# Kernel optimization log

Measured on AMD Instinct MI355X. Metric: run time of the kernel, lower is better.

## Reference

```python
"""Hybrid parallel-head-group backbone block for a latent diffusion / flow-matching generator.

Inputs:
  x      (BATCH, SEQ, D_MODEL)      noisy latent tokens (flattened grid, row = t // GRID_W, col = t % GRID_W)
  c      (BATCH, D_MODEL)           per-sample conditioning vector (timestep + pooled condition)
  ctx    (BATCH, CTX_LEN, D_MODEL)  context tokens (un-noised prefix of the same trunk)
  c_ctx  (D_MODEL,)                 learned conditioning vector used for context tokens
  per-layer weights stacked on a leading DEPTH axis.
Output:
  (BATCH, SEQ, D_MODEL) latent stream after DEPTH layers and a final RMSNorm.

Each layer: adaLN-modulated RMSNorm -> one combined input projection whose columns are split among
three parallel head groups [bidirectional mLSTM | chunked spatial-gating MLP | Conformer conv module]
-> concatenation -> one output projection -> gated residual; then adaLN-modulated RMSNorm -> SwiGLU FFN
-> gated residual. Context tokens share all weights, are modulated by c_ctx, and only read context;
the latent mLSTM scans start from the final context scan states of their direction.
"""
import math
import jax, jax.numpy as jnp
from jax import lax
import numpy as np

D_MODEL = 1024
BATCH = 16
SEQ = 2048
DEPTH = 2

CTX_LEN = 256
GRID_W = 64
EPS = 1e-6

MLSTM_HEADS = 4
MLSTM_HEAD_DIM = D_MODEL // 8
MLSTM_WIDTH = MLSTM_HEADS * MLSTM_HEAD_DIM
MLSTM_CHUNK = 128
FORGET_BIAS = 4.0
SGU_GROUPS = 4
SGU_WIDTH = D_MODEL // 4
SGU_CHUNK = 128
CONV_WIDTH = D_MODEL // 4
CONV_K = 31

MIX_WIDTH = MLSTM_WIDTH + SGU_WIDTH + CONV_WIDTH
FFN_HIDDEN = int(math.ceil(8 * D_MODEL / 3 / 256)) * 256

Q_OFF = 0
K_OFF = MLSTM_WIDTH
V_OFF = 2 * MLSTM_WIDTH
O_OFF = 3 * MLSTM_WIDTH
GATE_OFF = 4 * MLSTM_WIDTH
SGU_OFF = GATE_OFF + 4 * MLSTM_HEADS
CONV_OFF = SGU_OFF + 2 * SGU_WIDTH
IN_COLS = CONV_OFF + 2 * CONV_WIDTH


def rmsnorm(t, g):
    t32 = t.astype(jnp.float32)
    y = t32 * lax.rsqrt(jnp.mean(t32 * t32, axis=-1, keepdims=True) + EPS)
    return (y * g).astype(t.dtype)


def layernorm(t, g, b):
    t32 = t.astype(jnp.float32)
    mu = jnp.mean(t32, axis=-1, keepdims=True)
    d = t32 - mu
    var = jnp.mean(d * d, axis=-1, keepdims=True)
    return (d * lax.rsqrt(var + EPS) * g + b).astype(t.dtype)


def swiglu(h, w_gu, w_down):
    gate, up = jnp.split(h @ w_gu, 2, axis=-1)
    return (jax.nn.silu(gate) * up) @ w_down


def mlstm_inputs(p):
    B, L, _ = p.shape
    def heads(t):
        return t.reshape(B, L, MLSTM_HEADS, MLSTM_HEAD_DIM).transpose(0, 2, 1, 3).astype(jnp.float32)
    q = heads(p[..., Q_OFF:K_OFF])
    k = heads(p[..., K_OFF:V_OFF]) * (MLSTM_HEAD_DIM ** -0.5)
    v = heads(p[..., V_OFF:O_OFF])
    g = p[..., GATE_OFF:SGU_OFF].astype(jnp.float32).reshape(B, L, 4, MLSTM_HEADS).transpose(2, 0, 3, 1)
    gates = (g[0], jax.nn.log_sigmoid(g[1]), g[2], jax.nn.log_sigmoid(g[3]))
    return q, k, v, gates


def zero_state(batch):
    return (jnp.zeros((batch, MLSTM_HEADS, MLSTM_HEAD_DIM, MLSTM_HEAD_DIM), jnp.float32),
            jnp.zeros((batch, MLSTM_HEADS, MLSTM_HEAD_DIM), jnp.float32),
            jnp.zeros((batch, MLSTM_HEADS), jnp.float32))


def mlstm_scan(q, k, v, logi, logf, state, with_output):
    '''One-directional stabilised mLSTM in chunkwise-parallel form.
    q, k, v: (B, H, L, d); logi (exponential input gate pre-activation), logf (log sigmoid forget): (B, H, L).
    state = (C~ (B,H,dk,dv), n~ (B,H,dk), m (B,H)), with C = C~ exp(m).
    h_t = (C_t q_t) / max(|n_t . q_t|, 1) evaluated in stabilised form.'''
    B, H, L, d = q.shape
    nc = L // MLSTM_CHUNK
    def to_chunks(t):
        t = t.reshape((B, H, nc, MLSTM_CHUNK) + t.shape[3:])
        return jnp.moveaxis(t, 2, 0)
    xs = tuple(to_chunks(t) for t in (q, k, v, logi, logf))
    order = jnp.tril(jnp.ones((MLSTM_CHUNK, MLSTM_CHUNK), bool))

    def step(carry, inp):
        C, n, m = carry
        qc, kc, vc, ic, fc = inp
        b = jnp.cumsum(fc, axis=-1)
        b_last = b[..., -1]
        w_log = b_last[..., None] - b + ic
        m_new = jnp.maximum(b_last + m, jnp.max(w_log, axis=-1))
        decay = jnp.exp(b_last + m - m_new)
        ks = kc * jnp.exp(w_log - m_new[..., None])[..., None]
        C_new = decay[..., None, None] * C + jnp.einsum('bhsk,bhsv->bhkv', ks, vc)
        n_new = decay[..., None] * n + jnp.sum(ks, axis=2)
        if not with_output:
            return (C_new, n_new, m_new), None
        a = b + m[..., None]
        Dlog = b[..., :, None] - b[..., None, :] + ic[..., None, :]
        Dlog = jnp.where(order, Dlog, -jnp.inf)
        m_t = jnp.maximum(a, jnp.max(Dlog, axis=-1))
        w_inter = jnp.exp(a - m_t)
        s = jnp.einsum('bhtk,bhsk->bhts', qc, kc) * jnp.exp(Dlog - m_t[..., None])
        num = w_inter[..., None] * jnp.einsum('bhtk,bhkv->bhtv', qc, C) + jnp.einsum('bhts,bhsv->bhtv', s, vc)
        den = w_inter * jnp.einsum('bhtk,bhk->bht', qc, n) + jnp.sum(s, axis=-1)
        h = num / jnp.maximum(jnp.abs(den), jnp.exp(-m_t))[..., None]
        return (C_new, n_new, m_new), h

    state, hs = lax.scan(step, state, xs)
    if not with_output:
        return None, state
    h = jnp.moveaxis(hs, 0, 2).reshape(B, H, L, d)
    return h, state


def _flip(t):
    return jnp.flip(t, axis=2)


def mlstm_bidir(q, k, v, gates, init_f, init_b, with_output):
    logi_f, logf_f, logi_b, logf_b = gates
    h_f, st_f = mlstm_scan(q, k, v, logi_f, logf_f, init_f, with_output)
    h_b, st_b = mlstm_scan(_flip(q), _flip(k), _flip(v), _flip(logi_b), _flip(logf_b), init_b, with_output)
    h = h_f + _flip(h_b) if with_output else None
    return h, st_f, st_b


def mlstm_post(h, o_pre, g):
    B, H, L, d = h.shape
    h = h * lax.rsqrt(jnp.mean(h * h, axis=-1, keepdims=True) + EPS)
    h = h.transpose(0, 2, 1, 3).reshape(B, L, H * d) * g
    return (h * jax.nn.sigmoid(o_pre.astype(jnp.float32))).astype(o_pre.dtype)


def chunk_sgu(z, ln_g, ln_b, w_s, b_s):
    z = jax.nn.gelu(z)
    u, v = jnp.split(z, 2, axis=-1)
    v = layernorm(v, ln_g, ln_b)
    B, L, C = v.shape
    vg = v.reshape(B, L // SGU_CHUNK, SGU_CHUNK, SGU_GROUPS, C // SGU_GROUPS)
    mixed = jnp.einsum('gpq,bnqgc->bnpgc', w_s, vg) + b_s.T[:, :, None]
    return u * mixed.reshape(B, L, C)


def dwconv1d(y, w, b):
    kw, ch = w.shape
    out = lax.conv_general_dilated(y, w.reshape(kw, 1, ch).astype(y.dtype), window_strides=(1,),
                                   padding=[(kw // 2, kw // 2)], dimension_numbers=('NWC', 'WIO', 'NWC'),
                                   feature_group_count=ch)
    return out + b


def axial_dwconv(y, w, b):
    B, L, C = y.shape
    rows = L // GRID_W
    half = C // 2
    yr = dwconv1d(y[..., :half].reshape(B * rows, GRID_W, half), w[:, :half], b[:half]).reshape(B, L, half)
    yc = y[..., half:].reshape(B, rows, GRID_W, half).transpose(0, 2, 1, 3).reshape(B * GRID_W, rows, half)
    yc = dwconv1d(yc, w[:, half:], b[half:]).reshape(B, GRID_W, rows, half).transpose(0, 2, 1, 3).reshape(B, L, half)
    return jnp.concatenate([yr, yc], axis=-1)


def conformer_conv(z, w_dw, b_dw, ln_g, ln_b, grid):
    a, g = jnp.split(z, 2, axis=-1)
    y = a * jax.nn.sigmoid(g)
    y = axial_dwconv(y, w_dw, b_dw) if grid else dwconv1d(y, w_dw, b_dw)
    return jax.nn.silu(layernorm(y, ln_g, ln_b))


def mix_groups(p, h_mlstm, mlstm_g, sgu_ln_g, sgu_ln_b, sgu_w, sgu_b, conv_w, conv_b, conv_ln_g, conv_ln_b, grid):
    y_a = mlstm_post(h_mlstm, p[..., O_OFF:GATE_OFF], mlstm_g)
    y_b = chunk_sgu(p[..., SGU_OFF:CONV_OFF], sgu_ln_g, sgu_ln_b, sgu_w, sgu_b)
    y_c = conformer_conv(p[..., CONV_OFF:IN_COLS], conv_w, conv_b, conv_ln_g, conv_ln_b, grid)
    return jnp.concatenate([y_a, y_b, y_c], axis=-1)


def setup_inputs(seed: int = 0) -> dict:
    key = jax.random.key(seed)
    ks = jax.random.split(key, 24)
    def nrm(k, shape, scale):
        return jax.random.normal(k, shape, jnp.float32) * scale
    fb = np.zeros((IN_COLS,), np.float32)
    fb[GATE_OFF + MLSTM_HEADS:GATE_OFF + 2 * MLSTM_HEADS] = FORGET_BIAS
    fb[GATE_OFF + 3 * MLSTM_HEADS:GATE_OFF + 4 * MLSTM_HEADS] = FORGET_BIAS
    return {
        'x': nrm(ks[0], (BATCH, SEQ, D_MODEL), 1.0),
        'c': nrm(ks[1], (BATCH, D_MODEL), 1.0),
        'ctx': nrm(ks[2], (BATCH, CTX_LEN, D_MODEL), 1.0),
        'c_ctx': nrm(ks[3], (D_MODEL,), 1.0),
        'w_mod': nrm(ks[4], (DEPTH, D_MODEL, 6 * D_MODEL), 0.5 * D_MODEL ** -0.5),
        'b_mod': nrm(ks[5], (DEPTH, 6 * D_MODEL), 0.02),
        'norm1_g': 1.0 + nrm(ks[6], (DEPTH, D_MODEL), 0.02),
        'w_in': nrm(ks[7], (DEPTH, D_MODEL, IN_COLS), D_MODEL ** -0.5),
        'b_in': nrm(ks[8], (DEPTH, IN_COLS), 0.02) + jnp.asarray(fb),
        'mlstm_g': 1.0 + nrm(ks[9], (DEPTH, MLSTM_WIDTH), 0.02),
        'sgu_ln_g': 1.0 + nrm(ks[10], (DEPTH, SGU_WIDTH), 0.02),
        'sgu_ln_b': nrm(ks[11], (DEPTH, SGU_WIDTH), 0.02),
        'sgu_w': nrm(ks[12], (DEPTH, SGU_GROUPS, SGU_CHUNK, SGU_CHUNK), SGU_CHUNK ** -0.5),
        'sgu_b': nrm(ks[13], (DEPTH, SGU_GROUPS, SGU_CHUNK), 0.02),
        'conv_w': nrm(ks[14], (DEPTH, CONV_K, CONV_WIDTH), CONV_K ** -0.5),
        'conv_b': nrm(ks[15], (DEPTH, CONV_WIDTH), 0.02),
        'conv_ln_g': 1.0 + nrm(ks[16], (DEPTH, CONV_WIDTH), 0.02),
        'conv_ln_b': nrm(ks[17], (DEPTH, CONV_WIDTH), 0.02),
        'w_out': nrm(ks[18], (DEPTH, MIX_WIDTH, D_MODEL), MIX_WIDTH ** -0.5),
        'norm2_g': 1.0 + nrm(ks[19], (DEPTH, D_MODEL), 0.02),
        'w_gu': nrm(ks[20], (DEPTH, D_MODEL, 2 * FFN_HIDDEN), D_MODEL ** -0.5),
        'w_down': nrm(ks[21], (DEPTH, FFN_HIDDEN, D_MODEL), FFN_HIDDEN ** -0.5),
        'final_g': 1.0 + nrm(ks[22], (D_MODEL,), 0.02),
    }


def reference(x, c, ctx, c_ctx, w_mod, b_mod, norm1_g, w_in, b_in, mlstm_g, sgu_ln_g, sgu_ln_b, sgu_w, sgu_b,
              conv_w, conv_b, conv_ln_g, conv_ln_b, w_out, norm2_g, w_gu, w_down, final_g):
    batch = x.shape[0]
    c_act = jax.nn.silu(c)
    cc_act = jax.nn.silu(c_ctx)
    xc = ctx
    for l in range(DEPTH):
        last = l == DEPTH - 1
        mod = (c_act @ w_mod[l] + b_mod[l])[:, None, :]
        modc = cc_act @ w_mod[l] + b_mod[l]
        sh1, sc1, g1, sh2, sc2, g2 = jnp.split(mod, 6, axis=-1)
        shc1, scc1, gc1, shc2, scc2, gc2 = jnp.split(modc, 6, axis=-1)

        px = (rmsnorm(x, norm1_g[l]) * (1.0 + sc1) + sh1) @ w_in[l] + b_in[l]
        pc = (rmsnorm(xc, norm1_g[l]) * (1.0 + scc1) + shc1) @ w_in[l] + b_in[l]
        qx, kx, vx, gtx = mlstm_inputs(px)
        qc, kc, vc, gtc = mlstm_inputs(pc)
        zs = zero_state(batch)
        h_c, st_f, st_b = mlstm_bidir(qc, kc, vc, gtc, zs, zs, not last)
        h_x, _, _ = mlstm_bidir(qx, kx, vx, gtx, st_f, st_b, True)

        y_x = mix_groups(px, h_x, mlstm_g[l], sgu_ln_g[l], sgu_ln_b[l], sgu_w[l], sgu_b[l],
                         conv_w[l], conv_b[l], conv_ln_g[l], conv_ln_b[l], True)
        x = x + g1 * (y_x @ w_out[l])
        x = x + g2 * swiglu(rmsnorm(x, norm2_g[l]) * (1.0 + sc2) + sh2, w_gu[l], w_down[l])

        if not last:
            y_c = mix_groups(pc, h_c, mlstm_g[l], sgu_ln_g[l], sgu_ln_b[l], sgu_w[l], sgu_b[l],
                             conv_w[l], conv_b[l], conv_ln_g[l], conv_ln_b[l], False)
            xc = xc + gc1 * (y_c @ w_out[l])
            xc = xc + gc2 * swiglu(rmsnorm(xc, norm2_g[l]) * (1.0 + scc2) + shc2, w_gu[l], w_down[l])
    return rmsnorm(x, final_g)
```

## Files before the change

### kernel.hip

```cpp
#include <hip/hip_runtime.h>
#include <cstdio>
#include <cstdint>
#ifndef MK_ONE_LAUNCH
#define MK_ONE_LAUNCH 1
#endif
namespace pg8 {
#define PG8_LAS __attribute__((address_space(3)))
typedef unsigned short bf16_t;
typedef short bf16x8 __attribute__((ext_vector_type(8)));
typedef float f32x4 __attribute__((ext_vector_type(4)));
typedef unsigned u32x4 __attribute__((ext_vector_type(4)));
constexpr int BM = 256, BK = 64, HALF = 128, HTB = HALF * BK * 2  , STAGE_BYTES = 8 * HTB, NXCD = 8, WGM = 8;

__host__ __device__ __forceinline__ int lds_byte(int r, int c) { const int st = (r >> 4) * 2 + (c >> 5), rr = r & 15, cc = c & 31, ob = rr * 64 + cc * 2; return st * 1024 + (ob ^ (((ob >> 9) & 1) << 5)); }
__host__ __device__ __forceinline__ void stage_rc(int b, int& R, int& C) { const int st = b / 1024, sb = b % 1024, swz = sb ^ (((sb >> 9) & 1) << 5); R = (st >> 1) * 16 + swz / 64; C = (st & 1) * 32 + (swz % 64) / 2; }
__host__ __device__ __forceinline__ int perm32(int rho) { const int n = rho >> 4, i = rho & 15; return 8 * (i >> 2) + 4 * n + (i & 3); }

struct Unit { int pm, pn; };
struct Gemm { const bf16_t* A; const bf16_t* Bt; int M, N, K; };

struct StaticOrder {
    int nM, nN, nwg, G, c;
    __host__ __device__ void init(int M, int N, int G_, int c_) { nM = M / BM; nN = N / BM; nwg = nM * nN; G = G_; c = c_; }
    __host__ __device__ bool next(int i, Unit& u) const {
        const long L = (long)i * G + c; if (L >= nwg) return false;
        int wgid = (int)L; { const int q = nwg / NXCD, r = nwg % NXCD, xcd = wgid % NXCD, off = wgid / NXCD; wgid = (xcd < r ? xcd * (q + 1) : r * (q + 1) + (xcd - r) * q) + off; }
        const int nig = WGM * nN, gid = wgid / nig, fm = gid * WGM, gsz = (nM - fm) < WGM ? (nM - fm) : WGM;
        u.pm = fm + ((wgid % nig) % gsz); u.pn = (wgid % nig) / gsz; return true;
    }
    __device__ __forceinline__ void a_ready(const Unit&) const {}
    __device__ __forceinline__ void done(const Unit&) const {}
};

__device__ __forceinline__ unsigned cvt_pk_bf16(float lo, float hi) { unsigned r; asm volatile("v_cvt_pk_bf16_f32 %0, %1, %2" : "=v"(r) : "v"(lo), "v"(hi)); return r; }
template <class Epi, class Sched, bool ALIGN_EPI = false, bool SP2 = false>
__device__ __forceinline__ void gemm_phase(PG8_LAS unsigned char* lds, const Gemm g, const Sched& S, const Epi& E, const int tid) {
    const int wid = __builtin_amdgcn_readfirstlane(tid >> 6), lane = tid & 63, wr = wid >> 2, wc = wid & 3, fr = lane & 15, fq = lane >> 4;
    const int K = g.K, nt = K / BK;
    unsigned voffA[2], voffB[2];
#pragma unroll
    for (int i = 0; i < 2; ++i) { int R, C; stage_rc(tid * 16 + i * 8192, R, C); const int Rb = Epi::PERM ? ((R & ~31) + perm32(R & 31)) : R;
        voffA[i] = (unsigned)(R * K + C) * 2u; voffB[i] = (unsigned)(Rb * K + C) * 2u; }
    const size_t kstep = (size_t)(BK * 2);
    const size_t hstep = (size_t)HALF * K * 2;
    const size_t tstep = 2 * hstep;
    const unsigned ldsw = (unsigned)wid * 1024u;
    const int aoff = lds_byte(wr * 64 + fr, fq * 8), boff = lds_byte(wc * 32 + fr, fq * 8);
#define PG8_SA(b, h) (((b) * 2 + (h)) * HTB)
#define PG8_SB(b, h) ((4 + (b) * 2 + (h)) * HTB)
#define PG8_STAGE(bufoff, gbase, voff) do { _Pragma("unroll") for (int _i = 0; _i < 2; ++_i) \
        __builtin_amdgcn_global_load_lds((const unsigned*)((const char*)(gbase) + (voff)[_i]), (PG8_LAS unsigned*)(lds + (bufoff) + ldsw + _i * 8192), 16, 0, 0); } while (0)
#define PG8_LDA(dst, b, h) do { _Pragma("unroll") for (int m = 0; m < 4; ++m) _Pragma("unroll") for (int k = 0; k < 2; ++k) dst[m][k] = *(const PG8_LAS bf16x8*)(lds + PG8_SA(b, h) + aoff + m * 2048 + k * 1024); } while (0)
#define PG8_LDB(dst, b, h) do { _Pragma("unroll") for (int n = 0; n < 2; ++n) _Pragma("unroll") for (int k = 0; k < 2; ++k) dst[n][k] = *(const PG8_LAS bf16x8*)(lds + PG8_SB(b, h) + boff + n * 2048 + k * 1024); } while (0)
#define PG8_MMA(ai, bj, At, Bt) do { __builtin_amdgcn_s_setprio(1); _Pragma("unroll") for (int m = 0; m < 4; ++m) _Pragma("unroll") for (int n = 0; n < 2; ++n) _Pragma("unroll") for (int k = 0; k < 2; ++k) \
        acc[ai][bj][m][n] = __builtin_amdgcn_mfma_f32_16x16x32_bf16(Bt[n][k], At[m][k], acc[ai][bj][m][n], 0, 0, 0); __builtin_amdgcn_s_setprio(0); } while (0)
#define PG8_WAIT_V(n) asm volatile("s_waitcnt vmcnt(" #n ")" ::: "memory")
#define PG8_WAIT_L(n) asm volatile("s_waitcnt lgkmcnt(" #n ")" ::: "memory")
#define PG8_BAR __builtin_amdgcn_s_barrier()
#define PG8_SCHED __builtin_amdgcn_sched_barrier(0)
    Unit cur, nxt; int ui = 0;
    if (!S.next(0, cur)) return;
    f32x4 acc[2][2][4][2];
#pragma unroll
    for (int a = 0; a < 2; ++a)
#pragma unroll
        for (int b = 0; b < 2; ++b)
#pragma unroll
            for (int m = 0; m < 4; ++m)
#pragma unroll
                for (int n = 0; n < 2; ++n) acc[a][b][m][n] = (f32x4){0.f, 0.f, 0.f, 0.f};
    bf16x8 At[4][2], B0[2][2], B1[2][2];
    const char* cA = (const char*)g.A + (size_t)cur.pm * tstep; const char* cB = (const char*)g.Bt + (size_t)cur.pn * tstep;
    S.a_ready(cur);
    if constexpr (SP2) {
        PG8_STAGE(PG8_SB(0, 0), cB, voffB); PG8_STAGE(PG8_SB(0, 1), cB + hstep, voffB); PG8_STAGE(PG8_SA(0, 0), cA, voffA); PG8_STAGE(PG8_SA(0, 1), cA + hstep, voffA);
        if (wr == 1) PG8_BAR;
        PG8_WAIT_V(2); PG8_BAR;
        PG8_STAGE(PG8_SB(1, 0), cB + kstep, voffB); PG8_STAGE(PG8_SA(1, 0), cA + kstep, voffA); PG8_STAGE(PG8_SB(1, 1), cB + hstep + kstep, voffB);
        PG8_WAIT_V(6); PG8_BAR;
    } else {
        PG8_STAGE(PG8_SB(0, 0), cB, voffB); PG8_STAGE(PG8_SA(0, 0), cA, voffA); PG8_STAGE(PG8_SB(0, 1), cB + hstep, voffB); PG8_STAGE(PG8_SA(0, 1), cA + hstep, voffA);
        if (wr == 1) PG8_BAR;
        PG8_WAIT_V(4); PG8_BAR;
        PG8_STAGE(PG8_SB(1, 0), cB + kstep, voffB); PG8_STAGE(PG8_SA(1, 0), cA + kstep, voffA); PG8_STAGE(PG8_SB(1, 1), cB + hstep + kstep, voffB);
        PG8_WAIT_V(6); PG8_BAR;
    }
    for (;;) {
        const bool has_next = S.next(ui + 1, nxt);
        const char* nA = has_next ? (const char*)g.A + (size_t)nxt.pm * tstep : cA; const char* nB = has_next ? (const char*)g.Bt + (size_t)nxt.pn * tstep : cB;
        for (int t = 0; t < nt; t += 2) {
            const bool last = (t == nt - 2);
            const char* a1 = cA + (size_t)(t + 1) * kstep;
            const char* a2 = last ? nA : cA + (size_t)(t + 2) * kstep; const char* b2 = last ? nB : cB + (size_t)(t + 2) * kstep;
            const char* a3 = a2 + kstep; const char* b3 = b2 + kstep;
            if (last && has_next) S.a_ready(nxt);
            if constexpr (SP2) {
            PG8_LDB(B0, 0, 0); PG8_LDB(B1, 0, 1); PG8_SCHED; PG8_LDA(At, 0, 0); PG8_STAGE(PG8_SA(1, 1), a1 + hstep, voffA);
            PG8_WAIT_V(8); PG8_WAIT_L(0); PG8_BAR; PG8_MMA(0, 0, At, B0); PG8_MMA(0, 1, At, B1); PG8_BAR; PG8_SCHED;
            PG8_LDA(At, 0, 1); PG8_STAGE(PG8_SB(0, 0), b2, voffB); PG8_STAGE(PG8_SB(0, 1), b2 + hstep, voffB); PG8_STAGE(PG8_SA(0, 0), a2, voffA);
            PG8_WAIT_V(8); PG8_WAIT_L(0); PG8_BAR; PG8_MMA(1, 0, At, B0); PG8_MMA(1, 1, At, B1); PG8_BAR; PG8_SCHED;
            PG8_LDB(B0, 1, 0); PG8_LDB(B1, 1, 1); PG8_SCHED; PG8_LDA(At, 1, 0); PG8_STAGE(PG8_SA(0, 1), a2 + hstep, voffA);
            PG8_WAIT_V(8); PG8_WAIT_L(0); PG8_BAR; PG8_MMA(0, 0, At, B0); PG8_MMA(0, 1, At, B1); PG8_BAR; PG8_SCHED;
            PG8_LDA(At, 1, 1); PG8_STAGE(PG8_SB(1, 0), b3, voffB); PG8_STAGE(PG8_SB(1, 1), b3 + hstep, voffB); PG8_STAGE(PG8_SA(1, 0), a3, voffA);
            PG8_WAIT_V(8); PG8_WAIT_L(0); PG8_BAR; PG8_MMA(1, 0, At, B0); PG8_MMA(1, 1, At, B1); PG8_BAR; PG8_SCHED;
            } else {
            PG8_LDB(B0, 0, 0); PG8_SCHED; PG8_LDA(At, 0, 0); PG8_STAGE(PG8_SA(1, 1), a1 + hstep, voffA);
            PG8_WAIT_L(8); PG8_BAR; PG8_WAIT_L(0); PG8_MMA(0, 0, At, B0); PG8_BAR; PG8_SCHED;
            PG8_LDB(B1, 0, 1); PG8_STAGE(PG8_SB(0, 0), b2, voffB);
            PG8_BAR; PG8_WAIT_L(0); PG8_MMA(0, 1, At, B1); PG8_BAR;
            PG8_LDA(At, 0, 1); PG8_STAGE(PG8_SA(0, 0), a2, voffA);
            PG8_BAR; PG8_WAIT_L(0); PG8_MMA(1, 0, At, B0); PG8_BAR; PG8_SCHED;
            PG8_STAGE(PG8_SB(0, 1), b2 + hstep, voffB);
            PG8_WAIT_V(6); PG8_BAR; PG8_MMA(1, 1, At, B1); PG8_BAR;
            PG8_LDB(B0, 1, 0); PG8_SCHED; PG8_LDA(At, 1, 0); PG8_STAGE(PG8_SA(0, 1), a2 + hstep, voffA);
            PG8_WAIT_L(8); PG8_BAR; PG8_WAIT_L(0); PG8_MMA(0, 0, At, B0); PG8_BAR; PG8_SCHED;
            PG8_LDB(B1, 1, 1); PG8_STAGE(PG8_SB(1, 0), b3, voffB);
            PG8_BAR; PG8_WAIT_L(0); PG8_MMA(0, 1, At, B1); PG8_BAR;
            PG8_LDA(At, 1, 1); PG8_STAGE(PG8_SA(1, 0), a3, voffA);
            PG8_BAR; PG8_WAIT_L(0); PG8_MMA(1, 0, At, B0); PG8_BAR; PG8_SCHED;
            PG8_STAGE(PG8_SB(1, 1), b3 + hstep, voffB);
            PG8_WAIT_V(6); PG8_BAR; PG8_MMA(1, 1, At, B1); PG8_BAR;
            }
        }
        if constexpr (ALIGN_EPI) { if (wr == 0) PG8_BAR; }
        if constexpr (!Epi::AFTER_DRAIN) { E(acc, cur, wr, wc, fr, fq); S.done(cur); }
        if (!has_next) break;
#pragma unroll
        for (int a = 0; a < 2; ++a)
#pragma unroll
            for (int b = 0; b < 2; ++b)
#pragma unroll
                for (int m = 0; m < 4; ++m)
#pragma unroll
                    for (int n = 0; n < 2; ++n) acc[a][b][m][n] = (f32x4){0.f, 0.f, 0.f, 0.f};
        cur = nxt; cA = nA; cB = nB; ++ui;
        if constexpr (ALIGN_EPI) { if (wr == 1) PG8_BAR; }
    }
    PG8_WAIT_V(0);
    if constexpr (!ALIGN_EPI) { if (wr == 0) PG8_BAR; }
    PG8_BAR;
    if constexpr (Epi::AFTER_DRAIN) { E.fused(acc, cur, wr, wc, fr, fq, lds, wid, lane); S.done(cur); }
#undef PG8_SA
#undef PG8_SB
#undef PG8_STAGE
#undef PG8_LDA
#undef PG8_LDB
#undef PG8_MMA
#undef PG8_WAIT_V
#undef PG8_WAIT_L
#undef PG8_BAR
#undef PG8_SCHED
}
}
namespace pg8 {
__device__ __forceinline__ u32x4 pack8(const f32x4& v0, const f32x4& v1) { u32x4 w; w.x = cvt_pk_bf16(v0[0], v0[1]); w.y = cvt_pk_bf16(v0[2], v0[3]); w.z = cvt_pk_bf16(v1[0], v1[1]); w.w = cvt_pk_bf16(v1[2], v1[3]); return w; }
__device__ __forceinline__ float sigm(float x) { return __builtin_amdgcn_rcpf(1.0f + __expf(-x)); }
__device__ __forceinline__ f32x4 sigm4(const f32x4& v) { return (f32x4){sigm(v[0]), sigm(v[1]), sigm(v[2]), sigm(v[3])}; }
__device__ __forceinline__ float gelu_t(float x) { const float u = 1.5957691216057308f * (x + 0.044715f * x * x * x); return x * sigm(u); }
__device__ __forceinline__ f32x4 gelu4(const f32x4& v) { return (f32x4){gelu_t(v[0]), gelu_t(v[1]), gelu_t(v[2]), gelu_t(v[3])}; }

struct EpiIn {
    static constexpr bool PERM = true, AFTER_DRAIN = false;
    unsigned char* P; const float* bias;
    __device__ __forceinline__ void operator()(const f32x4 (&acc)[2][2][4][2], const Unit& u, int wr, int wc, int fr, int fq) const {
        const int pn = u.pn, row0 = u.pm * BM + wr * 64 + fr, cl = wc * 32 + 8 * fq;
        f32x4 bv[2][2];
#pragma unroll
        for (int bj = 0; bj < 2; ++bj)
#pragma unroll
            for (int n = 0; n < 2; ++n) bv[bj][n] = *(const f32x4*)(bias + pn * BM + bj * HALF + cl + 4 * n);
        if (pn < 10) {
            bf16_t* base = (bf16_t*)(P + (size_t)(pn >> 1) * (36u << 20));
            const float sc = (pn >= 2 && pn < 4) ? 0.08838834764831845f : 1.0f;
            const int act = pn < 6 ? 0 : pn < 8 ? 1 : 2;
            const int dcol = (pn & 1) * BM + cl;
#pragma unroll
            for (int ai = 0; ai < 2; ++ai)
#pragma unroll
                for (int m = 0; m < 4; ++m) { bf16_t* rowp = base + (size_t)(row0 + ai * HALF + m * 16) * 512 + dcol;
#pragma unroll
                    for (int bj = 0; bj < 2; ++bj) { f32x4 v0 = acc[ai][bj][m][0] + bv[bj][0], v1 = acc[ai][bj][m][1] + bv[bj][1];
                        if (act == 1) { v0 = sigm4(v0); v1 = sigm4(v1); } else if (act == 2) { v0 = gelu4(v0); v1 = gelu4(v1); } else { v0 = v0 * sc; v1 = v1 * sc; }
                        *(u32x4*)(rowp + bj * HALF) = pack8(v0, v1); } }
        } else if (pn < 12) {
            const int dcol = (pn - 10) * HALF + cl;
#pragma unroll
            for (int ai = 0; ai < 2; ++ai)
#pragma unroll
                for (int m = 0; m < 4; ++m) { bf16_t* rowp = (bf16_t*)(P + (size_t)5 * (36u << 20)) + (size_t)(row0 + ai * HALF + m * 16) * 256 + dcol;
                    const f32x4 a0 = acc[ai][0][m][0] + bv[0][0], a1 = acc[ai][0][m][1] + bv[0][1];
                    const f32x4 g0 = sigm4(acc[ai][1][m][0] + bv[1][0]), g1 = sigm4(acc[ai][1][m][1] + bv[1][1]);
                    *(u32x4*)rowp = pack8(a0 * g0, a1 * g1); }
        } else {
            if (wc == 0 && fq < 2) {
#pragma unroll
                for (int ai = 0; ai < 2; ++ai)
#pragma unroll
                    for (int m = 0; m < 4; ++m) { float* rowp = (float*)(P + (size_t)5 * (36u << 20) + (18u << 20)) + (size_t)(row0 + ai * HALF + m * 16) * 16 + 8 * fq;
                        *(f32x4*)rowp = acc[ai][0][m][0] + bv[0][0]; *(f32x4*)(rowp + 4) = acc[ai][0][m][1] + bv[0][1]; }
            }
        }
    }
};

struct EpiGU {
    static constexpr bool PERM = true, AFTER_DRAIN = false;
    bf16_t* H;
    __device__ __forceinline__ void operator()(const f32x4 (&acc)[2][2][4][2], const Unit& u, int wr, int wc, int fr, int fq) const {
        const int row0 = u.pm * BM + wr * 64 + fr, dcol = u.pn * HALF + wc * 32 + 8 * fq;
#pragma unroll
        for (int ai = 0; ai < 2; ++ai)
#pragma unroll
            for (int m = 0; m < 4; ++m) { bf16_t* rowp = H + (size_t)(row0 + ai * HALF + m * 16) * 2816 + dcol;
                const f32x4 g0 = acc[ai][0][m][0], g1 = acc[ai][0][m][1];
                *(u32x4*)rowp = pack8(g0 * sigm4(g0) * acc[ai][1][m][0], g1 * sigm4(g1) * acc[ai][1][m][1]); }
    }
};

struct EpiRes {
    static constexpr bool PERM = false, AFTER_DRAIN = false;
    const float* baseL; float* outL; const float* baseC; float* outC; const float* gate; int nlat;
    __device__ __forceinline__ void operator()(const f32x4 (&acc)[2][2][4][2], const Unit& u, int wr, int wc, int fr, int fq) const {
        const int trow = u.pm * BM; const bool lat = trow < nlat;
        const float* base = lat ? baseL + (size_t)trow * 1024 : baseC + (size_t)(trow - nlat) * 1024;
        float* out = lat ? outL + (size_t)trow * 1024 : outC + (size_t)(trow - nlat) * 1024;
        const float* gv = gate + (size_t)(lat ? (trow >> 11) : 16) * 6144;
        const int r0 = wr * 64 + fr, col0 = u.pn * BM + wc * 32 + 4 * fq;
        f32x4 g[2][2];
#pragma unroll
        for (int bj = 0; bj < 2; ++bj)
#pragma unroll
            for (int n = 0; n < 2; ++n) g[bj][n] = *(const f32x4*)(gv + col0 + bj * HALF + n * 16);
#pragma unroll
        for (int ai = 0; ai < 2; ++ai)
#pragma unroll
            for (int m = 0; m < 4; ++m) { const size_t off = (size_t)(r0 + ai * HALF + m * 16) * 1024 + col0;
#pragma unroll
                for (int bj = 0; bj < 2; ++bj)
#pragma unroll
                    for (int n = 0; n < 2; ++n) { const f32x4 b = *(const f32x4*)(base + off + bj * HALF + n * 16);
                        *(f32x4*)(out + off + bj * HALF + n * 16) = b + g[bj][n] * acc[ai][bj][m][n]; } }
    }
};
}
constexpr int D = 1024, NB = 16, SEQ = 2048, CTXL = 256, DEPTH = 2;
constexpr int ML = NB * SEQ, MC = NB * CTXL, MT = ML + MC;
constexpr int NIN_O = 3088, NIN = 3328, FF = 2816, NGU = 2 * FF;
constexpr int HW = 512;
constexpr int MODW = 6 * D;
constexpr float EPS = 1e-6f;
constexpr int NWAVES = 8, NTHREADS = 512;

constexpr size_t MiB = 1u << 20;
constexpr size_t WS_CTL = 0;
constexpr size_t WS_MOD = 1 * MiB;
constexpr size_t ZERO_BYTES = 2 * MiB;
constexpr size_t WS_BIN = 2 * MiB;
constexpr size_t WS_W = 3 * MiB, W_LAYER = 25 * MiB;
constexpr size_t WO_IN = 0, WO_OUT = 6 * MiB + 512 * 1024, WO_GU = WO_OUT + 2 * MiB, WO_DOWN = WO_GU + 11 * MiB;
constexpr size_t WS_XC = 53 * MiB;
constexpr size_t WS_A = 69 * MiB;
constexpr size_t WS_P = 141 * MiB;
constexpr size_t WS_Q = WS_P, WS_K = WS_Q + 36 * MiB, WS_V = WS_K + 36 * MiB, WS_OG = WS_V + 36 * MiB, WS_Z = WS_OG + 36 * MiB, WS_YC = WS_Z + 36 * MiB, WS_GT = WS_YC + 18 * MiB;
constexpr size_t WS_H = WS_P;
constexpr size_t WS_Y = 342 * MiB;
constexpr size_t WS_CT = WS_A;
constexpr size_t WS_NS = 454 * MiB, WS_TAB = 460 * MiB;
constexpr size_t WS_SWB = 2 * MiB + 65536;
constexpr size_t WS_CV = 418 * MiB;
constexpr size_t WS_END = 486 * MiB;
static_assert(WS_GT + (size_t)MT * 16 * 4 <= WS_Y && WS_H + (size_t)MT * FF * 2 <= WS_Y && WS_W + 2 * W_LAYER <= WS_XC && WO_DOWN + (size_t)D * FF * 2 <= W_LAYER, "ws map");

constexpr int RING_BYTES = 131072, MISC_OFF = RING_BYTES + 320, LDS_BYTES = 147456;

#define GAS __attribute__((address_space(1)))
#define LAS __attribute__((address_space(3)))
typedef unsigned short bf16;
typedef unsigned v4u __attribute__((ext_vector_type(4)));
typedef unsigned v2u __attribute__((ext_vector_type(2)));
typedef float f32x4 __attribute__((ext_vector_type(4)));
typedef float f32x2 __attribute__((ext_vector_type(2)));
#define LDS_WAIT() asm volatile("s_waitcnt lgkmcnt(0)" ::: "memory")
__device__ __forceinline__ unsigned f2bf(float f) { unsigned u = __builtin_bit_cast(unsigned, f); return (u + 0x7fffu + ((u >> 16) & 1u)) >> 16; }
__device__ __forceinline__ unsigned pk2(float lo, float hi) { return f2bf(lo) | (f2bf(hi) << 16); }
__device__ __forceinline__ float bf2f(unsigned short b) { return __builtin_bit_cast(float, (unsigned)b << 16); }
__device__ __forceinline__ float bflo(unsigned w) { return __builtin_bit_cast(float, w << 16); }
__device__ __forceinline__ float bfhi(unsigned w) { return __builtin_bit_cast(float, w & 0xffff0000u); }
__device__ __forceinline__ float fsigmoid(float x) { return __builtin_amdgcn_rcpf(1.0f + __expf(-x)); }
__device__ __forceinline__ float wave_sum(float v) {
#pragma unroll
    for (int o = 1; o < 64; o <<= 1) v += __shfl_xor(v, o);
    return v;
}
__device__ __forceinline__ int modrow_of(int row) { return row < ML ? (row >> 11) : 16; }
#define XB_TMO      128
#define XB_XCNT(j)  (256  + 64 * (j))
#define XB_XSUB(j)  (1280 + 64 * (j))
#define XB_XGEN(j)  (2304 + 64 * (j))
#define XB_TOP      3328
#define XB_TOPGEN   3392
#define XCD_BAR_WORDS 3456
#define XB_SPIN_CAP (1u << 18)

__device__ __forceinline__ unsigned xb_ld(unsigned* p)              { return __hip_atomic_load(p, __ATOMIC_RELAXED, __HIP_MEMORY_SCOPE_AGENT); }
__device__ __forceinline__ unsigned xb_add(unsigned* p, unsigned v) { return __hip_atomic_fetch_add(p, v, __ATOMIC_RELAXED, __HIP_MEMORY_SCOPE_AGENT); }
__device__ __forceinline__ unsigned xb_xcc_id() { return (unsigned)__builtin_amdgcn_s_getreg((3 << 11) | 20) & 0xFu; }
#define XB_SPIN(cond, bar) do { unsigned _sp = 0; while (cond) { __builtin_amdgcn_s_sleep(1); \
    if ((++_sp & 255u) == 0u) { if (xb_ld(&(bar)[XB_TMO])) break; if (_sp > XB_SPIN_CAP) { atomicAdd(&(bar)[XB_TMO], 1u); break; } } } } while (0)

struct XcdBarrier {
    unsigned* bar; unsigned x;
    volatile LAS unsigned* st;
};

__device__ __forceinline__ XcdBarrier xcd_barrier_post(unsigned* bar, volatile LAS unsigned* st) {
    XcdBarrier b; b.bar = bar; b.x = xb_xcc_id(); b.st = st;
    if (threadIdx.x == 0) (void)xb_add(&bar[XB_XCNT(b.x)], 1u);
    return b;
}
__device__ __forceinline__ void xcd_barrier_complete(unsigned* bar, unsigned x, unsigned& nloc, unsigned& nx) {
    const unsigned G = gridDim.x * gridDim.y * gridDim.z;
    unsigned sum, cnt, mine, sp = 0u;
    for (;;) {
        sum = 0u; cnt = 0u; mine = 0u;
#pragma unroll
        for (unsigned j = 0; j < 16; ++j) { const unsigned c = xb_ld(&bar[XB_XCNT(j)]); sum += c; cnt += (c > 0u) ? 1u : 0u; mine = (j == x) ? c : mine; }
        if (sum == G) break;
        __builtin_amdgcn_s_sleep(1);
        if ((++sp & 255u) == 0u) { if (xb_ld(&bar[XB_TMO])) break; if (sp > XB_SPIN_CAP) { atomicAdd(&bar[XB_TMO], 1u); break; } }
    }
    nloc = mine > 0u ? mine : 1u; nx = cnt > 0u ? cnt : 1u;
}

__device__ __forceinline__ void xcd_barrier(const XcdBarrier& b) {
    asm volatile("s_waitcnt vmcnt(0)" ::: "memory");
    __syncthreads();
    if (threadIdx.x == 0) {
        unsigned* bar = b.bar;
        __builtin_amdgcn_s_waitcnt(0);
        unsigned nloc = b.st[0], nx = b.st[1];
        if (nloc == 0u) { xcd_barrier_complete(bar, b.x, nloc, nx); b.st[0] = nloc; b.st[1] = nx; }
        const unsigned old = xb_add(&bar[XB_XSUB(b.x)], 1u);
        const unsigned gen = old / nloc;
        if (old + 1u == (gen + 1u) * nloc) {
            __builtin_amdgcn_fence(__ATOMIC_RELEASE, "agent");
            asm volatile("s_waitcnt vmcnt(0)" ::: "memory");
            const unsigned og = xb_add(&bar[XB_TOP], 1u);
            const unsigned tg = og / nx;
            if (og + 1u == (tg + 1u) * nx) xb_add(&bar[XB_TOPGEN], 1u);
            else XB_SPIN(xb_ld(&bar[XB_TOPGEN]) == tg, bar);
            __builtin_amdgcn_fence(__ATOMIC_ACQUIRE, "agent");
            xb_add(&bar[XB_XGEN(b.x)], 1u);
            asm volatile("s_waitcnt vmcnt(0)" ::: "memory");
        } else {
            XB_SPIN(xb_ld(&bar[XB_XGEN(b.x)]) == gen, bar);
            __builtin_amdgcn_fence(__ATOMIC_ACQUIRE, "agent");
            asm volatile("s_waitcnt vmcnt(0)" ::: "memory");
        }
    }
    __syncthreads();
}

struct Args { const float* in[23]; float* out; unsigned char* ws; int ph_lo, ph_hi; };
enum { I_X = 0, I_C, I_CTX, I_CCTX, I_WMOD, I_BMOD, I_N1G, I_WIN, I_BIN, I_MG, I_SLG, I_SLB, I_SW, I_SB, I_CW, I_CB, I_CLG, I_CLB, I_WOUT, I_N2G, I_WGU, I_WDOWN, I_FG };

__device__ __forceinline__ int win_src_col(int n) {
    if (n < 2048) return n;
    if (n < 2560) return n + 16;
    if (n < 3072) { const int j = n - 2560, tile = j >> 8, jj = j & 255; return 2576 + (jj >> 7) * 256 + tile * 128 + (jj & 127); }
    if (n < 3088) return 2048 + (n - 3072);
    return -1;
}
__device__ __forceinline__ int wgu_src_col(int n) { const int tile = n >> 8, jj = n & 255; return (jj >> 7) * FF + tile * 128 + (jj & 127); }

__device__ __forceinline__ void transpose_item(const float* W, int K, int Nsrc, bf16* WT, int n0, int srcc0, int nvalid, int k0, LAS float* scr, int lane) {
    const int c = lane & 31;
#pragma unroll 8
    for (int i = 0; i < 32; ++i) { const int kk = 2 * i + (lane >> 5);
        float v = 0.f; if (srcc0 >= 0 && c < nvalid) v = W[(size_t)(k0 + kk) * Nsrc + srcc0 + c];
        scr[kk * 33 + c] = v; }
    LDS_WAIT(); asm volatile("" ::: "memory");
    const int c8 = lane & 7;
#pragma unroll
    for (int j = 0; j < 4; ++j) { const int n = (lane >> 3) + 8 * j; const LAS float* s = scr + (8 * c8) * 33 + n;
        v4u o; o.x = pk2(s[0 * 33], s[1 * 33]); o.y = pk2(s[2 * 33], s[3 * 33]); o.z = pk2(s[4 * 33], s[5 * 33]); o.w = pk2(s[6 * 33], s[7 * 33]);
        *(v4u*)(WT + (size_t)(n0 + n) * K + k0 + 8 * c8) = o; }
    LDS_WAIT(); asm volatile("" ::: "memory");
}

__device__ __forceinline__ void phase_prologue(const Args& a, LAS unsigned char* lds, int G, int tid, int lane, int wave) {
    unsigned char* ws = a.ws;
    LAS float* scr = (LAS float*)(lds + wave * 16384);
    const int gw = blockIdx.x * NWAVES + wave, NGW = G * NWAVES;
    constexpr int I_IN = 16 * (NIN / 32), I_OUT = 16 * 32, I_GU = 16 * (NGU / 32), I_DN = (FF / 64) * 32, I_LAYER = I_IN + I_OUT + I_GU + I_DN;
    for (int it = gw; it < 2 * I_LAYER; it += NGW) {
        const int l = it / I_LAYER; int r = it % I_LAYER;
        unsigned char* wl = ws + WS_W + (size_t)l * W_LAYER;
        if (r < I_IN) { const int kb = r / (NIN / 32), nb = r % (NIN / 32), n0 = nb * 32, sc = win_src_col(n0);
            transpose_item(a.in[I_WIN] + (size_t)l * D * NIN_O, D, NIN_O, (bf16*)(wl + WO_IN), n0, sc, n0 == 3072 ? 16 : 32, kb * 64, scr, lane); continue; }
        r -= I_IN;
        if (r < I_OUT) { const int kb = r / 32, nb = r % 32;
            transpose_item(a.in[I_WOUT] + (size_t)l * D * D, D, D, (bf16*)(wl + WO_OUT), nb * 32, nb * 32, 32, kb * 64, scr, lane); continue; }
        r -= I_OUT;
        if (r < I_GU) { const int kb = r / (NGU / 32), nb = r % (NGU / 32), n0 = nb * 32;
            transpose_item(a.in[I_WGU] + (size_t)l * D * NGU, D, NGU, (bf16*)(wl + WO_GU), n0, wgu_src_col(n0), 32, kb * 64, scr, lane); continue; }
        r -= I_GU;
        { const int kb = r / 32, nb = r % 32;
            transpose_item(a.in[I_WDOWN] + (size_t)l * FF * D, FF, D, (bf16*)(wl + WO_DOWN), nb * 32, nb * 32, 32, kb * 64, scr, lane); }
    }
    for (int e = blockIdx.x * NTHREADS + tid; e < 2 * NIN; e += G * NTHREADS) { const int l = e / NIN, n = e % NIN, s = win_src_col(n);
        ((float*)(ws + WS_BIN))[e] = s >= 0 ? a.in[I_BIN][l * NIN_O + s] : 0.f; }
    for (int e = blockIdx.x * NTHREADS + tid; e < 2 * 4 * 128 * 128; e += G * NTHREADS) ((bf16*)(ws + WS_SWB))[e] = (bf16)f2bf(a.in[I_SW][e]);
    __syncthreads();
    LAS float* sl = (LAS float*)lds;
    float* MOD = (float*)(ws + WS_MOD);
    for (int it = blockIdx.x; it < 2 * 12 * 16; it += G) {
        const int l = it / 192, jb = (it % 192) / 16, ks = it % 16;
        for (int e = tid; e < 17 * 64; e += NTHREADS) { const int r = e >> 6, k = e & 63; const float cv = r < 16 ? a.in[I_C][r * D + ks * 64 + k] : a.in[I_CCTX][ks * 64 + k]; sl[e] = cv * fsigmoid(cv); }
        __syncthreads();
        const int j = jb * 512 + tid;
        float acc[17];
#pragma unroll
        for (int r = 0; r < 17; ++r) acc[r] = 0.f;
        const float* wp = a.in[I_WMOD] + (size_t)l * D * MODW + (size_t)(ks * 64) * MODW + j;
#pragma unroll 4
        for (int k = 0; k < 64; ++k) { const float w = wp[(size_t)k * MODW];
#pragma unroll
            for (int r = 0; r < 17; ++r) acc[r] += sl[r * 64 + k] * w; }
        const float bm = ks == 0 ? a.in[I_BMOD][l * MODW + j] : 0.f;
#pragma unroll
        for (int r = 0; r < 17; ++r) atomicAdd(MOD + (size_t)(l * 17 + r) * MODW + j, acc[r] + bm);
        __syncthreads();
    }
}

__device__ __forceinline__ void phase_norm(const float* xl, const float* xc, bf16* A, const float* g, const float* mod, int sh_off, int nrows, int G, int lane, int wave) {
    const int gw = blockIdx.x * NWAVES + wave, NGW = G * NWAVES;
    for (int r = gw; r < nrows; r += NGW) {
        const float* xr = r < ML ? xl + (size_t)r * D : xc + (size_t)(r - ML) * D;
        const float* mr = mod + (size_t)modrow_of(r) * MODW + sh_off;
        f32x4 v[4]; float s = 0.f;
#pragma unroll
        for (int j = 0; j < 4; ++j) { v[j] = ((const f32x4*)xr)[lane + 64 * j]; s += (v[j].x * v[j].x + v[j].y * v[j].y) + (v[j].z * v[j].z + v[j].w * v[j].w); }
        const float rstd = 1.0f / sqrtf(wave_sum(s) * (1.0f / D) + EPS);
        unsigned long long* o8 = (unsigned long long*)(A + (size_t)r * D) + lane;
#pragma unroll
        for (int j = 0; j < 4; ++j) { const int c = (lane + 64 * j) * 4;
            const f32x4 gg = *(const f32x4*)(g + c), sh = *(const f32x4*)(mr + c), sc = *(const f32x4*)(mr + D + c);
            const f32x4 y = v[j] * rstd * gg * (1.0f + sc) + sh;
            o8[64 * j] = (unsigned long long)pk2(y.x, y.y) | ((unsigned long long)pk2(y.z, y.w) << 32); }
    }
}

__device__ __forceinline__ void phase_final(float* x, const float* g, int G, int lane, int wave) {
    const int gw = blockIdx.x * NWAVES + wave, NGW = G * NWAVES;
    for (int r = gw; r < ML; r += NGW) {
        float* xr = x + (size_t)r * D;
        f32x4 v[4]; float s = 0.f;
#pragma unroll
        for (int j = 0; j < 4; ++j) { v[j] = ((const f32x4*)xr)[lane + 64 * j]; s += (v[j].x * v[j].x + v[j].y * v[j].y) + (v[j].z * v[j].z + v[j].w * v[j].w); }
        const float rstd = 1.0f / sqrtf(wave_sum(s) * (1.0f / D) + EPS);
#pragma unroll
        for (int j = 0; j < 4; ++j) { const f32x4 gg = ((const f32x4*)g)[lane + 64 * j]; ((f32x4*)xr)[lane + 64 * j] = v[j] * rstd * gg; }
    }
}

constexpr int TB = 16;
__device__ __forceinline__ void mlstm_scan_item(const bf16* Q, const bf16* K, const bf16* V, const float* GT, float* HS0, float* HS1, int item, bool ctx_out, LAS unsigned char* lds, int tid) {
    const int b = item >> 3, h = (item >> 1) & 3, dir = item & 1;
    const int dv = tid & 127, kq = tid >> 7;
    LAS float* kbuf = (LAS float*)lds;
    LAS float* vbuf = kbuf + TB * 128;
    LAS float* qbuf = vbuf + TB * 128;
    LAS float* ibuf = qbuf + TB * 128;
    LAS float* fbuf = ibuf + TB;
    LAS float* red = fbuf + TB;
    LAS float* redd = red + 2 * 4 * 128;
    float* HS = dir ? HS1 : HS0;
    float C[32], nn[32];
#pragma unroll
    for (int j = 0; j < 32; ++j) { C[j] = 0.f; nn[j] = 0.f; }
    float m = 0.f; int par = 0;
    for (int s0 = 0; s0 < CTXL + SEQ; s0 += TB) {
        const bool isctx = s0 < CTXL; const int len = isctx ? CTXL : SEQ, i0 = isctx ? s0 : s0 - CTXL;
        const int rbase = isctx ? ML + b * CTXL : b * SEQ;
        for (int e = tid; e < TB * 384; e += NTHREADS) { const int tok = e / 384, c = e % 384, which = c >> 7, d = c & 127;
            const int t = dir ? (len - 1 - (i0 + tok)) : (i0 + tok); const size_t off = (size_t)(rbase + t) * HW + h * 128 + d;
            const bf16* src = which == 0 ? K : which == 1 ? V : Q;
            (which == 0 ? kbuf : which == 1 ? vbuf : qbuf)[tok * 128 + d] = bf2f(src[off]); }
        if (tid < TB) { const int t = dir ? (len - 1 - (i0 + tid)) : (i0 + tid); const float* gp = GT + (size_t)(rbase + t) * 16 + dir * 8 + h;
            const float iv = gp[0], fv = gp[4];
            ibuf[tid] = iv; fbuf[tid] = fminf(fv, 0.f) - log1pf(__expf(-fabsf(fv))); }
        __syncthreads();
        const bool wr_out = !isctx || ctx_out;
        for (int tok = 0; tok < TB; ++tok) {
            const float it = ibuf[tok], lf = fbuf[tok];
            const float mn = fmaxf(lf + m, it), aa = __expf(lf + m - mn), bc = __expf(it - mn); m = mn;
            const float vv = vbuf[tok * 128 + dv] * bc;
            float part = 0.f, dpart = 0.f;
            const LAS float* kp = kbuf + tok * 128 + kq * 32; const LAS float* qp = qbuf + tok * 128 + kq * 32;
#pragma unroll
            for (int j = 0; j < 32; ++j) { const float kk = kp[j], qq = qp[j];
                C[j] = aa * C[j] + kk * vv; part += C[j] * qq;
                nn[j] = aa * nn[j] + bc * kk; dpart += nn[j] * qq; }
            red[(par * 4 + kq) * 128 + dv] = part; if (dv == 0) redd[par * 4 + kq] = dpart;
            __syncthreads();
            if (tid < 128 && wr_out) {
                const float num = (red[(par * 4 + 0) * 128 + tid] + red[(par * 4 + 1) * 128 + tid]) + (red[(par * 4 + 2) * 128 + tid] + red[(par * 4 + 3) * 128 + tid]);
                const float den = (redd[par * 4 + 0] + redd[par * 4 + 1]) + (redd[par * 4 + 2] + redd[par * 4 + 3]);
                const int t = dir ? (len - 1 - (i0 + tok)) : (i0 + tok);
                HS[(size_t)(rbase + t) * HW + h * 128 + tid] = num / fmaxf(fabsf(den), __expf(-m));
            }
            par ^= 1;
        }
    }
    __syncthreads();
}

__device__ __forceinline__ void phase_mlstm_post(const float* HS0, const float* HS1, const bf16* OG, const float* mg, bf16* Y, int nrows, int G, int lane, int wave) {
    const int gw = blockIdx.x * NWAVES + wave, NGW = G * NWAVES;
    for (int r = gw; r < nrows; r += NGW) {
        const size_t off = (size_t)r * HW + lane * 8;
        const f32x4 a0 = *(const f32x4*)(HS0 + off), a1 = *(const f32x4*)(HS0 + off + 4), b0 = *(const f32x4*)(HS1 + off), b1 = *(const f32x4*)(HS1 + off + 4);
        const f32x4 h0 = a0 + b0, h1 = a1 + b1;
        float s = (h0.x * h0.x + h0.y * h0.y) + (h0.z * h0.z + h0.w * h0.w) + (h1.x * h1.x + h1.y * h1.y) + (h1.z * h1.z + h1.w * h1.w);
        s += __shfl_xor(s, 1); s += __shfl_xor(s, 2); s += __shfl_xor(s, 4); s += __shfl_xor(s, 8);
        const float rs = 1.0f / sqrtf(s * (1.0f / 128.0f) + EPS);
        const v4u og = *(const v4u*)(OG + off);
        const f32x4 g0 = *(const f32x4*)(mg + lane * 8), g1 = *(const f32x4*)(mg + lane * 8 + 4);
        v4u o;
        o.x = pk2(h0.x * rs * g0.x * bflo(og.x), h0.y * rs * g0.y * bfhi(og.x)); o.y = pk2(h0.z * rs * g0.z * bflo(og.y), h0.w * rs * g0.w * bfhi(og.y));
        o.z = pk2(h1.x * rs * g1.x * bflo(og.z), h1.y * rs * g1.y * bfhi(og.z)); o.w = pk2(h1.z * rs * g1.z * bflo(og.w), h1.w * rs * g1.w * bfhi(og.w));
        *(v4u*)(Y + (size_t)r * D + lane * 8) = o;
    }
}

__device__ __forceinline__ void sgu_item(const bf16* Z, const float* lg, const float* lb, const float* sw, const float* sb, bf16* Y, int chunk, LAS unsigned char* lds, int tid, int lane, int wave) {
    LAS float* vn = (LAS float*)lds;
    const int row0 = chunk * 128;
    for (int t = wave; t < 128; t += NWAVES) {
        const v2u raw = *(const v2u*)(Z + (size_t)(row0 + t) * 512 + 256 + lane * 4);
        const float x0 = bflo(raw.x), x1 = bfhi(raw.x), x2 = bflo(raw.y), x3 = bfhi(raw.y);
        const float mu = wave_sum((x0 + x1) + (x2 + x3)) * (1.0f / 256.0f);
        const float d0 = x0 - mu, d1 = x1 - mu, d2 = x2 - mu, d3 = x3 - mu;
        const float var = wave_sum((d0 * d0 + d1 * d1) + (d2 * d2 + d3 * d3)) * (1.0f / 256.0f);
        const float rs = 1.0f / sqrtf(var + EPS);
        const f32x4 g = *(const f32x4*)(lg + lane * 4), bb = *(const f32x4*)(lb + lane * 4);
        *(LAS f32x4*)(vn + t * 256 + lane * 4) = (f32x4){d0 * rs * g.x + bb.x, d1 * rs * g.y + bb.y, d2 * rs * g.z + bb.z, d3 * rs * g.w + bb.w};
    }
    __syncthreads();
    const int ch = tid & 255, ph = tid >> 8, g = __builtin_amdgcn_readfirstlane(ch >> 6);
    const float* wg = sw + (size_t)g * 128 * 128; const float* bg = sb + g * 128;
    for (int p = ph * 64; p < ph * 64 + 64; ++p) {
        const float* wr = wg + p * 128; float acc = 0.f;
#pragma unroll 8
        for (int q = 0; q < 128; ++q) acc += wr[q] * vn[q * 256 + ch];
        const float u = bf2f(Z[(size_t)(row0 + p) * 512 + ch]);
        Y[(size_t)(row0 + p) * D + 512 + ch] = (bf16)f2bf(u * (acc + bg[p]));
    }
    __syncthreads();
}

__device__ __forceinline__ void conv_rows(const bf16* YC, const float* cw, const float* cb, const float* lg, const float* lb, bf16* Y, int row0, int nrows, int lane, int wave) {
    const int c0 = lane * 4;
    for (int rr = wave; rr < nrows; rr += NWAVES) {
        const int r = row0 + rr;
        f32x4 acc = *(const f32x4*)(cb + c0);
        int base, pos, len, stride;
        if (r < ML) { const int b = r >> 11, t = r & 2047;
            if (lane < 32) { base = (b << 11) + (t & ~63); pos = t & 63; len = 64; stride = 1; }
            else           { base = (b << 11) + (t & 63); pos = t >> 6; len = 32; stride = 64; } }
        else { const int rc = r - ML; base = ML + (rc & ~255); pos = rc & 255; len = 256; stride = 1; }
#pragma unroll 1
        for (int k = 0; k < 31; ++k) { const int p = pos + k - 15;
            if (p >= 0 && p < len) { const v2u raw = *(const v2u*)(YC + (size_t)(base + p * stride) * 256 + c0); const f32x4 w = *(const f32x4*)(cw + k * 256 + c0);
                acc.x += w.x * bflo(raw.x); acc.y += w.y * bfhi(raw.x); acc.z += w.z * bflo(raw.y); acc.w += w.w * bfhi(raw.y); } }
        const float mu = wave_sum((acc.x + acc.y) + (acc.z + acc.w)) * (1.0f / 256.0f);
        const float d0 = acc.x - mu, d1 = acc.y - mu, d2 = acc.z - mu, d3 = acc.w - mu;
        const float var = wave_sum((d0 * d0 + d1 * d1) + (d2 * d2 + d3 * d3)) * (1.0f / 256.0f);
        const float rs = 1.0f / sqrtf(var + EPS);
        const f32x4 g = *(const f32x4*)(lg + c0), bb = *(const f32x4*)(lb + c0);
        float y0 = d0 * rs * g.x + bb.x, y1 = d1 * rs * g.y + bb.y, y2 = d2 * rs * g.z + bb.z, y3 = d3 * rs * g.w + bb.w;
        y0 *= fsigmoid(y0); y1 *= fsigmoid(y1); y2 *= fsigmoid(y2); y3 *= fsigmoid(y3);
        v2u o; o.x = pk2(y0, y1); o.y = pk2(y2, y3);
        *(v2u*)(Y + (size_t)r * D + 768 + c0) = o;
    }
}
typedef short bf16x8_t __attribute__((ext_vector_type(8)));
typedef short s16x4_t __attribute__((ext_vector_type(4)));
typedef short v4i16_t __attribute__((ext_vector_type(4)));
typedef float f32x16 __attribute__((ext_vector_type(16)));
typedef __bf16 bf16x2_t __attribute__((ext_vector_type(2)));
__device__ __forceinline__ unsigned cvtpk(float lo, float hi) { f32x2 v = {lo, hi}; bf16x2_t b = __builtin_convertvector(v, bf16x2_t); return __builtin_bit_cast(unsigned, b); }
__device__ __forceinline__ s16x4_t tr16(const LAS unsigned char* p) { return __builtin_bit_cast(s16x4_t, __builtin_amdgcn_ds_read_tr16_b64_v4i16((LAS v4i16_t*)p)); }
__device__ __forceinline__ bf16x8_t cat8(s16x4_t lo, s16x4_t hi) { return __builtin_shufflevector(lo, hi, 0, 1, 2, 3, 4, 5, 6, 7); }
#define MFMA32(a, b, c) __builtin_amdgcn_mfma_f32_32x32x16_bf16((a), (b), (c), 0, 0, 0)
__device__ __forceinline__ int crow(int reg, int hh) { return (reg & 3) + 8 * (reg >> 2) + 4 * hh; }
__device__ __forceinline__ int chunk_row0(int b, int a) { return a < 2 ? ML + b * CTXL + a * 128 : b * SEQ + (a - 2) * 128; }
__device__ __forceinline__ int chunk_of_step(int j, int dir) { return dir == 0 ? j : (j == 0 ? 1 : (j == 1 ? 0 : 19 - j)); }
__device__ __forceinline__ float log_sigmoid(float x) { return fminf(x, 0.f) - log1pf(__expf(-fabsf(x))); }
__device__ __forceinline__ float lane_get(float x, int src_lane) { return __builtin_bit_cast(float, __builtin_amdgcn_ds_bpermute(src_lane << 2, __builtin_bit_cast(int, x))); }
__device__ __forceinline__ float wave_incl_add(float x, int lane) {
#pragma unroll
    for (int o = 1; o < 64; o <<= 1) { const float y = lane_get(x, lane - o); if (lane >= o) x += y; }
    return x;
}
__device__ __forceinline__ float wave_incl_max(float x, int lane) {
#pragma unroll
    for (int o = 1; o < 64; o <<= 1) { const float y = lane_get(x, lane - o); if (lane >= o) x = fmaxf(x, y); }
    return x;
}
__device__ __forceinline__ float wave_max(float v, int lane) {
#pragma unroll
    for (int o = 1; o < 64; o <<= 1) v = fmaxf(v, lane_get(v, lane ^ o));
    return v;
}
__device__ __forceinline__ v4u scale8(const v4u& w, float s) {
    v4u o; o.x = cvtpk(bflo(w.x) * s, bfhi(w.x) * s); o.y = cvtpk(bflo(w.y) * s, bfhi(w.y) * s); o.z = cvtpk(bflo(w.z) * s, bfhi(w.z) * s); o.w = cvtpk(bflo(w.w) * s, bfhi(w.w) * s); return o;
}
constexpr int MX_OFF = RING_BYTES + 1024;

#define dpp_f(x, ctrl) __builtin_bit_cast(float, __builtin_amdgcn_update_dpp(0, __builtin_bit_cast(int, (float)(x)), (ctrl), 0xf, 0xf, false))
#define ROW_SUM16(x) do { x += dpp_f(x, 0x121); x += dpp_f(x, 0x122); x += dpp_f(x, 0x124); x += dpp_f(x, 0x128); } while (0)
__device__ __forceinline__ int swz_off(int row, int chunk) { return row * 256 + 16 * (chunk ^ (((row & 3) << 2) | ((row >> 2) & 3))); }

#define ST_LOAD(kr, vr, jj) do { const int row0_ = chunk_row0(b, chunk_of_step((jj), dir)); \
        _Pragma("unroll") for (int i = 0; i < 4; ++i) { const int pc = tid + NTHREADS * i; kr[i] = *(const v4u*)(K + (size_t)(row0_ + (pc >> 4)) * HW + h * 128 + (pc & 15) * 8); } \
        _Pragma("unroll") for (int i = 0; i < 2; ++i) { const int pc = tid + NTHREADS * i; vr[i] = *(const v4u*)(V + (size_t)(row0_ + (pc >> 3)) * HW + h * 128 + dvh * 64 + (pc & 7) * 8); } } while (0)
#define ST_WRITE(kr, vr, jj) do { LAS unsigned char* Kn = Kimg + ((jj) & 1) * 32768; LAS unsigned char* Vn = Vimg + ((jj) & 1) * 16384; \
        _Pragma("unroll") for (int i = 0; i < 4; ++i) { const int pc = tid + NTHREADS * i; *(LAS v4u*)(Kn + pc * 16) = kr[i]; } \
        _Pragma("unroll") for (int i = 0; i < 2; ++i) { const int pc = tid + NTHREADS * i, s_ = pc >> 3; *(LAS v4u*)(Vn + pc * 16) = scale8(vr[i], kap[(jj) * 128 + (dir ? 127 - s_ : s_)]); } } while (0)
#define ST_STEP(j, krL, vrL, krW, vrW) do { \
        __syncthreads(); \
        const int a = chunk_of_step((j), dir); \
        if ((j) + 2 < 18) ST_LOAD(krL, vrL, (j) + 2); \
        if (a >= 2 || store_ctx) { \
            bf16* cp = CT + ((size_t)(seq * 18 + a) * 128 + dvh * 64 + dvt * 32 + r) * 128 + dkt * 32 + 4 * hh; \
            _Pragma("unroll") for (int g = 0; g < 4; ++g) { v2u o; o.x = cvtpk(acc[4 * g], acc[4 * g + 1]); o.y = cvtpk(acc[4 * g + 2], acc[4 * g + 3]); *(v2u*)(cp + 8 * g) = o; } \
            if (dvh == 0) NS[(size_t)(seq * 18 + a) * 512 + tid] = nn; } \
        const float delta = cs[64 + (j)]; \
        _Pragma("unroll") for (int i = 0; i < 16; ++i) acc[i] *= delta; \
        const LAS unsigned char* Kb = Kimg + ((j) & 1) * 32768; const LAS unsigned char* Vb = Vimg + ((j) & 1) * 16384; \
        _Pragma("unroll") for (int ks = 0; ks < 8; ++ks) { \
            const LAS unsigned char* ka = Kb + (16 * ks + 8 * hh + q) * 256 + 2 * (32 * dkt + 16 * blk + 4 * p); \
            const LAS unsigned char* va = Vb + (16 * ks + 8 * hh + q) * 128 + 2 * (32 * dvt + 16 * blk + 4 * p); \
            const bf16x8_t A = cat8(tr16(ka), tr16(ka + 4 * 256)), B = cat8(tr16(va), tr16(va + 4 * 128)); \
            acc = MFMA32(A, B, acc); } \
        if (dvh == 0) { float s_ = 0.f; const int sq = tid >> 7, dk = tid & 127; \
            _Pragma("unroll 8") for (int t = 32 * sq; t < 32 * sq + 32; ++t) s_ += kap[(j) * 128 + (dir ? 127 - t : t)] * bf2f(*(const LAS unsigned short*)(Kb + t * 256 + dk * 2)); \
            nn = delta * nn + s_; } \
        if ((j) + 1 < 18) ST_WRITE(krW, vrW, (j) + 1); \
    } while (0)
__device__ __forceinline__ void mlstm_state_item(const bf16* K, const bf16* V, const float* GT, bf16* CT, float* NS, float* TAB, int item, bool store_ctx, LAS unsigned char* lds, int tid) {
    asm volatile("" : "+v"(tid));
    const int lane = tid & 63, wave = __builtin_amdgcn_readfirstlane(tid >> 6);
    const int dvh = item & 1, dir = (item >> 1) & 1, h = (item >> 2) & 3, b = item >> 4;
    const int seq = (b * 4 + h) * 2 + dir;
    LAS unsigned char* Kimg = lds;
    LAS unsigned char* Vimg = lds + 65536;
    LAS float* kap = (LAS float*)(lds + 98304);
    LAS float* gb = kap + 2304;
    LAS float* ib = gb + 2304;
    LAS float* cs = ib + 2304;
    for (int e = tid; e < 2304; e += NTHREADS) { const int j = e >> 7, tau = e & 127, a = chunk_of_step(j, dir), t = dir ? 127 - tau : tau;
        const float* gp = GT + (size_t)(chunk_row0(b, a) + t) * 16 + dir * 8 + h; ib[e] = gp[0]; gb[e] = log_sigmoid(gp[4]); }
    __syncthreads();
    for (int j = wave; j < 18; j += NWAVES) {
        const float x0 = gb[j * 128 + 2 * lane], x1 = gb[j * 128 + 2 * lane + 1];
        const float sc = wave_incl_add(x0 + x1, lane);
        const float b0 = sc - x1, b1 = sc, g0 = ib[j * 128 + 2 * lane] - b0, g1 = ib[j * 128 + 2 * lane + 1] - b1;
        const float ip = wave_incl_max(fmaxf(g0, g1), lane);
        float ex = lane_get(ip, lane - 1); if (lane == 0) ex = -INFINITY;
        gb[j * 128 + 2 * lane] = g0; gb[j * 128 + 2 * lane + 1] = g1;
        ib[j * 128 + 2 * lane] = fmaxf(ex, g0); ib[j * 128 + 2 * lane + 1] = ip;
        kap[j * 128 + 2 * lane] = b0; kap[j * 128 + 2 * lane + 1] = b1;
        const float pm = lane_get(ip, 63), bl = lane_get(sc, 63);
        if (lane == 0) { cs[j] = bl; cs[32 + j] = pm; }
    }
    __syncthreads();
    if (tid < 18) { float m = 0.f, mp = 0.f, Ml = 0.f;
        for (int j = 0; j <= tid; ++j) { mp = m; Ml = fmaxf(m, cs[32 + j]); m = cs[j] + Ml; }
        cs[64 + tid] = __expf(mp - Ml); cs[96 + tid] = Ml; cs[128 + tid] = mp; }
    __syncthreads();
    for (int e = tid; e < 2304; e += NTHREADS) { const int j = e >> 7, tau = e & 127;
        const float g = gb[e], pm = ib[e], bb = kap[e], mp = cs[128 + j], M = fmaxf(mp, pm);
        if (dvh == 0) { const int a = chunk_of_step(j, dir), t = dir ? 127 - tau : tau; float* tp = TAB + (size_t)(seq * 18 + a) * 512 + t;
            tp[0] = g; tp[128] = M; tp[256] = __expf(mp - M); tp[384] = __expf(-(bb + M)); }
        kap[e] = __expf(g - cs[96 + j]); }
    __syncthreads();

    const int r = lane & 31, hh = lane >> 5, i16 = lane & 15, q = i16 >> 2, p = i16 & 3, blk = (lane >> 4) & 1;
    const int dkt = wave & 3, dvt = wave >> 2;
    f32x16 acc;
#pragma unroll
    for (int i = 0; i < 16; ++i) acc[i] = 0.f;
    float nn = 0.f;
    v4u kA[4], vA[2], kB[4], vB[2];
    ST_LOAD(kA, vA, 0); ST_WRITE(kA, vA, 0); ST_LOAD(kB, vB, 1);
#pragma unroll 1
    for (int jj = 0; jj < 18; jj += 2) {
        ST_STEP(jj, kA, vA, kB, vB);
        ST_STEP(jj + 1, kB, vB, kA, vA);
    }
    __syncthreads();
}
#undef ST_LOAD
#undef ST_WRITE
#undef ST_STEP

template <int TB>
__device__ __forceinline__ void mlstm_weights(const f32x16 (&S)[4], bf16x8_t (&pb)[4][2], const LAS float* GA, int t, int hh, int lane, float qnf, float qnb, float& sff, float& sfb) {
    const float Mf = GA[128 + t], Mb = GA[512 + 128 + t];
    float rsf = 0.f, rsb = 0.f;
#pragma unroll
    for (int st = 0; st < 4; ++st) {
#pragma unroll
        for (int g = 0; g < 4; ++g) {
            const int s0 = 32 * st + 8 * g + 4 * hh;
            if (st < TB) { const f32x4 gv = *(const LAS f32x4*)(GA + s0);
#pragma unroll
                for (int e = 0; e < 4; ++e) rsf += S[st][4 * g + e] * __expf(gv[e] - Mf);
            } else if (st > TB) { const f32x4 gv = *(const LAS f32x4*)(GA + 512 + s0);
#pragma unroll
                for (int e = 0; e < 4; ++e) rsb += S[st][4 * g + e] * __expf(gv[e] - Mb);
            } else { const f32x4 gf = *(const LAS f32x4*)(GA + s0), gbv = *(const LAS f32x4*)(GA + 512 + s0);
#pragma unroll
                for (int e = 0; e < 4; ++e) { const float dts = (float)(t - (s0 + e));
                    const float wf = __expf(gf[e] - Mf + fminf(dts, 0.f) * 1e30f), wb = __expf(gbv[e] - Mb - fmaxf(dts, 0.f) * 1e30f);
                    rsf += S[st][4 * g + e] * wf; rsb += S[st][4 * g + e] * wb; }
            }
        }
        __builtin_amdgcn_sched_barrier(0);
    }
    rsf += lane_get(rsf, lane ^ 32); rsb += lane_get(rsb, lane ^ 32);
    const float alf = GA[256 + t], alb = GA[512 + 256 + t];
    const float invf = 1.0f / fmaxf(fabsf(alf * qnf + rsf), GA[384 + t]), invb = 1.0f / fmaxf(fabsf(alb * qnb + rsb), GA[512 + 384 + t]);
    sff = alf * invf; sfb = alb * invb;
    __builtin_amdgcn_sched_barrier(0);
    float Mf2 = Mf, Mb2 = Mb; asm volatile("" : "+v"(Mf2), "+v"(Mb2));
#pragma unroll
    for (int st = 0; st < 4; ++st) {
        float pv[16];
#pragma unroll
        for (int g = 0; g < 4; ++g) {
            const int s0 = 32 * st + 8 * g + 4 * hh;
            if (st < TB) { const f32x4 gv = *(const LAS f32x4*)(GA + s0);
#pragma unroll
                for (int e = 0; e < 4; ++e) pv[4 * g + e] = S[st][4 * g + e] * (__expf(gv[e] - Mf2) * invf);
            } else if (st > TB) { const f32x4 gv = *(const LAS f32x4*)(GA + 512 + s0);
#pragma unroll
                for (int e = 0; e < 4; ++e) pv[4 * g + e] = S[st][4 * g + e] * (__expf(gv[e] - Mb2) * invb);
            } else { const f32x4 gf = *(const LAS f32x4*)(GA + s0), gbv = *(const LAS f32x4*)(GA + 512 + s0);
#pragma unroll
                for (int e = 0; e < 4; ++e) { const float dts = (float)(t - (s0 + e));
                    const float wf = __expf(gf[e] - Mf2 + fminf(dts, 0.f) * 1e30f), wb = __expf(gbv[e] - Mb2 - fmaxf(dts, 0.f) * 1e30f);
                    pv[4 * g + e] = S[st][4 * g + e] * (wf * invf + wb * invb); }
            }
        }
#pragma unroll
        for (int sp = 0; sp < 2; ++sp) { v4u w; w.x = cvtpk(pv[8 * sp], pv[8 * sp + 1]); w.y = cvtpk(pv[8 * sp + 2], pv[8 * sp + 3]); w.z = cvtpk(pv[8 * sp + 4], pv[8 * sp + 5]); w.w = cvtpk(pv[8 * sp + 6], pv[8 * sp + 7]);
            pb[st][sp] = __builtin_bit_cast(bf16x8_t, w); }
        __builtin_amdgcn_sched_barrier(0);
    }
}

__device__ __forceinline__ void mlstm_out_phase(const bf16* Q, const bf16* K, const bf16* V, const bf16* OG, const bf16* CT, const float* NS, const float* TAB,
                                                const float* mg, bf16* Y, int abase, int G, LAS unsigned char* lds, int tid) {
    asm volatile("" : "+v"(tid));
    const int wave = __builtin_amdgcn_readfirstlane(tid >> 6);
    const int na = 18 - abase, nitems = 64 * na;
    int it = blockIdx.x;
    if (it >= nitems) return;
    LAS unsigned char* Kimg = lds; LAS unsigned char* Vimg = lds + 32768; LAS unsigned char* Cf = lds + 65536; LAS unsigned char* Cb = lds + 98304;
    LAS float* GA = (LAS float*)(lds + MX_OFF);
    LAS float* NSL = GA + 1024;
    LAS float* SSQ = NSL + 256;
    const int tb = wave & 3, dh = wave >> 2;
    v4u kr[4], vr[4], tabr; float nsr[4];
#define OUT_PREFETCH(item_) do { const int bh_ = (item_) / na, a_ = abase + (item_) % na, b_ = bh_ >> 2, h_ = bh_ & 3, row0_ = chunk_row0(b_, a_), sq_ = (b_ * 4 + h_) * 2; \
        _Pragma("unroll") for (int i = 0; i < 4; ++i) { const int pc = tid + NTHREADS * i; const size_t go = (size_t)(row0_ + (pc >> 4)) * HW + h_ * 128 + (pc & 15) * 8; kr[i] = *(const v4u*)(K + go); vr[i] = *(const v4u*)(V + go); } \
        if (tid < 256) tabr = *(const v4u*)(TAB + (size_t)((sq_ + (tid >> 7)) * 18 + a_) * 512 + (tid & 127) * 4); \
        else { const int e_ = tid - 256; const float* np_ = NS + (size_t)((sq_ + (e_ >> 7)) * 18 + a_) * 512 + (e_ & 127); nsr[0] = np_[0]; nsr[1] = np_[128]; nsr[2] = np_[256]; nsr[3] = np_[384]; } } while (0)
    OUT_PREFETCH(it);
#pragma unroll 1
    for (;;) {
        asm volatile("" : "+v"(tid));
        const int lane = tid & 63, r = lane & 31, hh = lane >> 5, i16 = lane & 15, q = i16 >> 2, p = i16 & 3, blk = (lane >> 4) & 1;
        const int t = 32 * tb + r;
        const int bh = it / na, a = abase + it % na, b = bh >> 2, h = bh & 3;
        const int row0 = chunk_row0(b, a), seqf = (b * 4 + h) * 2, seqb = seqf + 1;
#pragma unroll
        for (int i = 0; i < 4; ++i) { const int pc = tid + NTHREADS * i, so = swz_off(pc >> 4, pc & 15); *(LAS v4u*)(Kimg + so) = kr[i]; *(LAS v4u*)(Vimg + so) = vr[i]; }
        if (tid < 256) *(LAS v4u*)(GA + (tid >> 7) * 512 + (tid & 127) * 4) = tabr;
        else NSL[tid - 256] = (nsr[0] + nsr[1]) + (nsr[2] + nsr[3]);
        bf16x8_t qf[8];
#pragma unroll
        for (int ks = 0; ks < 8; ++ks) qf[ks] = *(const bf16x8_t*)(Q + (size_t)(row0 + t) * HW + h * 128 + 16 * ks + 8 * hh);
        __syncthreads();
        f32x16 S[4];
#pragma unroll
        for (int st = 0; st < 4; ++st)
#pragma unroll
            for (int i = 0; i < 16; ++i) S[st][i] = 0.f;
#pragma unroll
        for (int ks = 0; ks < 8; ++ks) {
#pragma unroll
            for (int st = 0; st < 4; ++st) { const bf16x8_t A = *(const LAS bf16x8_t*)(Kimg + swz_off(32 * st + r, 2 * ks + hh)); S[st] = MFMA32(A, qf[ks], S[st]); }
            __builtin_amdgcn_sched_barrier(0); }
        { const unsigned char* cfp = (const unsigned char*)(CT + (size_t)(seqf * 18 + a) * 16384); const unsigned char* cbp = (const unsigned char*)(CT + (size_t)(seqb * 18 + a) * 16384);
#pragma unroll
          for (int i = 0; i < 4; ++i) { const int n = 4 * wave + i, row = 4 * n + (lane >> 4), dc = (lane & 15) ^ (((row & 3) << 2) | ((row >> 2) & 3)); const int go = row * 256 + dc * 16;
              __builtin_amdgcn_global_load_lds((const unsigned*)(cfp + go), (LAS unsigned*)(Cf + n * 1024), 16, 0, 0);
              __builtin_amdgcn_global_load_lds((const unsigned*)(cbp + go), (LAS unsigned*)(Cb + n * 1024), 16, 0, 0); } }
        __builtin_amdgcn_sched_barrier(0);
        float qnf = 0.f, qnb = 0.f;
#pragma unroll
        for (int ks = 0; ks < 8; ++ks)
#pragma unroll
            for (int j = 0; j < 8; ++j) { const float qv = bf2f((unsigned short)qf[ks][j]); const int dk = 16 * ks + 8 * hh + j; qnf += qv * NSL[dk]; qnb += qv * NSL[128 + dk]; }
        qnf += lane_get(qnf, lane ^ 32); qnb += lane_get(qnb, lane ^ 32);
        __builtin_amdgcn_sched_barrier(0);
        bf16x8_t pb[4][2];
        float sff, sfb;
        switch (tb) {
            case 0: mlstm_weights<0>(S, pb, GA, t, hh, lane, qnf, qnb, sff, sfb); break;
            case 1: mlstm_weights<1>(S, pb, GA, t, hh, lane, qnf, qnb, sff, sfb); break;
            case 2: mlstm_weights<2>(S, pb, GA, t, hh, lane, qnf, qnb, sff, sfb); break;
            default: mlstm_weights<3>(S, pb, GA, t, hh, lane, qnf, qnb, sff, sfb); break;
        }
        __builtin_amdgcn_sched_barrier(0);
        const int itn = it + G; const bool more = itn < nitems;
        if (more) OUT_PREFETCH(itn);
        bf16x8_t qf2[8];
#pragma unroll
        for (int ks = 0; ks < 8; ++ks) qf2[ks] = *(const bf16x8_t*)(Q + (size_t)(row0 + t) * HW + h * 128 + 16 * ks + 8 * hh);
        __syncthreads();
        f32x16 Hc[2];
#pragma unroll
        for (int d = 0; d < 2; ++d)
#pragma unroll
            for (int i = 0; i < 16; ++i) Hc[d][i] = 0.f;
#pragma unroll
        for (int d = 0; d < 2; ++d) { const int dvt = 2 * dh + d;
#pragma unroll
            for (int st = 0; st < 4; ++st)
#pragma unroll
                for (int sp = 0; sp < 2; ++sp) { const int vrow = 32 * st + 16 * sp + 4 * hh + q, vch = 4 * dvt + 2 * blk + (p >> 1);
                    const bf16x8_t A = cat8(tr16(Vimg + swz_off(vrow, vch) + 8 * (p & 1)), tr16(Vimg + swz_off(vrow + 8, vch) + 8 * (p & 1))); Hc[d] = MFMA32(A, pb[st][sp], Hc[d]); if (sp) __builtin_amdgcn_sched_barrier(0); } }
        v2u ogr[2][4];
#pragma unroll
        for (int d = 0; d < 2; ++d)
#pragma unroll
            for (int g = 0; g < 4; ++g) ogr[d][g] = *(const v2u*)(OG + (size_t)(row0 + t) * HW + h * 128 + 32 * (2 * dh + d) + 8 * g + 4 * hh);
        __builtin_amdgcn_sched_barrier(0);
#pragma unroll
        for (int dd = 0; dd < 2; ++dd) {
            const float sfac = dd ? sfb : sff; const LAS unsigned char* Cimg = dd ? Cb : Cf;
            bf16x8_t qs[8];
#pragma unroll
            for (int ks = 0; ks < 8; ++ks) { v4u w;
                w.x = cvtpk(bf2f((unsigned short)qf2[ks][0]) * sfac, bf2f((unsigned short)qf2[ks][1]) * sfac); w.y = cvtpk(bf2f((unsigned short)qf2[ks][2]) * sfac, bf2f((unsigned short)qf2[ks][3]) * sfac);
                w.z = cvtpk(bf2f((unsigned short)qf2[ks][4]) * sfac, bf2f((unsigned short)qf2[ks][5]) * sfac); w.w = cvtpk(bf2f((unsigned short)qf2[ks][6]) * sfac, bf2f((unsigned short)qf2[ks][7]) * sfac);
                qs[ks] = __builtin_bit_cast(bf16x8_t, w); }
#pragma unroll
            for (int d = 0; d < 2; ++d) { const int dvt = 2 * dh + d;
#pragma unroll
                for (int ks = 0; ks < 8; ++ks) { const bf16x8_t A = *(const LAS bf16x8_t*)(Cimg + swz_off(32 * dvt + r, 2 * ks + hh)); Hc[d] = MFMA32(A, qs[ks], Hc[d]); if (ks & 1) __builtin_amdgcn_sched_barrier(0); } }
        }
        __builtin_amdgcn_sched_barrier(0);
        float ss = 0.f;
#pragma unroll
        for (int d = 0; d < 2; ++d)
#pragma unroll
            for (int i = 0; i < 16; ++i) ss += Hc[d][i] * Hc[d][i];
        ss += lane_get(ss, lane ^ 32);
        if (hh == 0) SSQ[dh * 128 + t] = ss;
        __syncthreads();
        const float rr = 1.0f / sqrtf((SSQ[t] + SSQ[128 + t]) * (1.0f / 128.0f) + EPS);
#pragma unroll
        for (int d = 0; d < 2; ++d)
#pragma unroll
            for (int g = 0; g < 4; ++g) { const int dv = 32 * (2 * dh + d) + 8 * g + 4 * hh;
                const v2u og = ogr[d][g]; const f32x4 gg = *(const f32x4*)(mg + h * 128 + dv);
                v2u o; o.x = cvtpk(Hc[d][4 * g] * rr * gg.x * bflo(og.x), Hc[d][4 * g + 1] * rr * gg.y * bfhi(og.x)); o.y = cvtpk(Hc[d][4 * g + 2] * rr * gg.z * bflo(og.y), Hc[d][4 * g + 3] * rr * gg.w * bfhi(og.y));
                *(v2u*)(Y + (size_t)(row0 + t) * D + h * 128 + dv) = o; }
        if (!more) break;
        it = itn;
    }
#undef OUT_PREFETCH
    __syncthreads();
}
__device__ __forceinline__ void sgu_item_mfma(const bf16* Z, const float* lg, const float* lb, const bf16* swb, const float* sb, bf16* Y, int chunk, LAS unsigned char* lds, int tid) {
    asm volatile("" : "+v"(tid));
    const int lane = tid & 63, wave = __builtin_amdgcn_readfirstlane(tid >> 6);
    const int row0 = chunk * 128;
    LAS unsigned char* VN = lds;
    {
        const int l16 = lane & 15, tq = lane >> 4;
        f32x4 gg[4], bb[4];
#pragma unroll
        for (int c = 0; c < 4; ++c) { gg[c] = *(const f32x4*)(lg + l16 * 16 + 4 * c); bb[c] = *(const f32x4*)(lb + l16 * 16 + 4 * c); }
        v4u raw[4][2];
#pragma unroll
        for (int tt = 0; tt < 4; ++tt) { const bf16* zp = Z + (size_t)(row0 + wave * 16 + 4 * tt + tq) * 512 + 256 + l16 * 16; raw[tt][0] = *(const v4u*)zp; raw[tt][1] = *(const v4u*)(zp + 8); }
#pragma unroll
        for (int tt = 0; tt < 4; ++tt) { const int t = wave * 16 + 4 * tt + tq;
            float x[16];
#pragma unroll
            for (int c = 0; c < 2; ++c) { x[8 * c] = bflo(raw[tt][c].x); x[8 * c + 1] = bfhi(raw[tt][c].x); x[8 * c + 2] = bflo(raw[tt][c].y); x[8 * c + 3] = bfhi(raw[tt][c].y);
                x[8 * c + 4] = bflo(raw[tt][c].z); x[8 * c + 5] = bfhi(raw[tt][c].z); x[8 * c + 6] = bflo(raw[tt][c].w); x[8 * c + 7] = bfhi(raw[tt][c].w); }
            float s = 0.f;
#pragma unroll
            for (int c = 0; c < 16; ++c) s += x[c];
            ROW_SUM16(s);
            const float mu = s * (1.0f / 256.0f); float vs = 0.f;
#pragma unroll
            for (int c = 0; c < 16; ++c) { x[c] -= mu; vs += x[c] * x[c]; }
            ROW_SUM16(vs);
            const float rs = 1.0f / sqrtf(vs * (1.0f / 256.0f) + EPS);
            v4u o0, o1;
            o0.x = cvtpk(x[0] * rs * gg[0].x + bb[0].x, x[1] * rs * gg[0].y + bb[0].y); o0.y = cvtpk(x[2] * rs * gg[0].z + bb[0].z, x[3] * rs * gg[0].w + bb[0].w);
            o0.z = cvtpk(x[4] * rs * gg[1].x + bb[1].x, x[5] * rs * gg[1].y + bb[1].y); o0.w = cvtpk(x[6] * rs * gg[1].z + bb[1].z, x[7] * rs * gg[1].w + bb[1].w);
            o1.x = cvtpk(x[8] * rs * gg[2].x + bb[2].x, x[9] * rs * gg[2].y + bb[2].y); o1.y = cvtpk(x[10] * rs * gg[2].z + bb[2].z, x[11] * rs * gg[2].w + bb[2].w);
            o1.z = cvtpk(x[12] * rs * gg[3].x + bb[3].x, x[13] * rs * gg[3].y + bb[3].y); o1.w = cvtpk(x[14] * rs * gg[3].z + bb[3].z, x[15] * rs * gg[3].w + bb[3].w);
            *(LAS v4u*)(VN + t * 512 + l16 * 32) = o0; *(LAS v4u*)(VN + t * 512 + l16 * 32 + 16) = o1; }
    }
    __syncthreads();
    const int r = lane & 31, hh = lane >> 5, i16 = lane & 15, q = i16 >> 2, p = i16 & 3, blk = (lane >> 4) & 1;
    const int g = wave >> 1, ct = wave & 1;
    bf16x8_t af[8];
#pragma unroll
    for (int ks = 0; ks < 8; ++ks) { const LAS unsigned char* va = VN + (16 * ks + 8 * hh + q) * 512 + 2 * (64 * g + 32 * ct + 16 * blk + 4 * p); af[ks] = cat8(tr16(va), tr16(va + 4 * 512)); }
    const bf16* wg = swb + (size_t)g * 128 * 128;
#pragma unroll 1
    for (int pt = 0; pt < 4; ++pt) {
        f32x16 acc;
#pragma unroll
        for (int i = 0; i < 16; ++i) acc[i] = 0.f;
        bf16x8_t bfr[8];
#pragma unroll
        for (int ks = 0; ks < 8; ++ks) bfr[ks] = *(const bf16x8_t*)(wg + (size_t)(32 * pt + r) * 128 + 16 * ks + 8 * hh);
#pragma unroll
        for (int ks = 0; ks < 8; ++ks) acc = MFMA32(af[ks], bfr[ks], acc);
        const int tok = row0 + 32 * pt + r;
        const float bs = sb[g * 128 + 32 * pt + r];
#pragma unroll
        for (int gq = 0; gq < 4; ++gq) { const int ch = 64 * g + 32 * ct + 8 * gq + 4 * hh;
            const v2u u = *(const v2u*)(Z + (size_t)tok * 512 + ch);
            v2u o; o.x = cvtpk(bflo(u.x) * (acc[4 * gq] + bs), bfhi(u.x) * (acc[4 * gq + 1] + bs)); o.y = cvtpk(bflo(u.y) * (acc[4 * gq + 2] + bs), bfhi(u.y) * (acc[4 * gq + 3] + bs));
            *(v2u*)(Y + (size_t)tok * D + 512 + ch) = o; }
    }
    __syncthreads();
}

__device__ __forceinline__ void conv_wave_item(const bf16* YC, const float* cw, const float* cb, float* CV, int item, int lane) {
    int base, stride, len, p0, ch0;
    if (item < 1024) { const int b = item >> 6, gr = (item >> 1) & 31; base = b * SEQ + gr * 64; stride = 1; len = 64; p0 = 32 * (item & 1); ch0 = 0; }
    else if (item < 2048) { const int it = item - 1024, b = it >> 6, c = it & 63; base = b * SEQ + c; stride = 64; len = 32; p0 = 0; ch0 = 128; }
    else { const int it = item - 2048, b = it >> 4, half = (it >> 3) & 1, sg = it & 7; base = ML + b * CTXL; stride = 1; len = 256; p0 = 32 * sg; ch0 = 128 * half; }
    const int ch = ch0 + 2 * lane;
    unsigned xin[62];
#pragma unroll
    for (int pp = 0; pp < 62; ++pp) { const int pos = p0 + pp - 15;
        xin[pp] = (pos >= 0 && pos < len) ? *(const unsigned*)(YC + (size_t)(base + pos * stride) * 256 + ch) : 0u; }
    f32x2 wk[31];
#pragma unroll
    for (int k = 0; k < 31; ++k) wk[k] = *(const f32x2*)(cw + k * 256 + ch);
    const f32x2 bias = *(const f32x2*)(cb + ch);
#pragma unroll
    for (int o = 0; o < 32; ++o) { f32x2 acc = bias;
#pragma unroll
        for (int k = 0; k < 31; ++k) { const unsigned w = xin[o + k]; acc.x += wk[k].x * bflo(w); acc.y += wk[k].y * bfhi(w); }
        *(f32x2*)(CV + (size_t)(base + (p0 + o) * stride) * 256 + ch) = acc; }
}

__device__ __forceinline__ void conv_finalize(const float* CV, const float* lg, const float* lb, bf16* Y, int nrows, int G, int tid) {
    asm volatile("" : "+v"(tid));
    const int lane = tid & 63, wave = __builtin_amdgcn_readfirstlane(tid >> 6);
    const int gw = blockIdx.x * NWAVES + wave, NGW = G * NWAVES;
    const int l16 = lane & 15, tq = lane >> 4;
    f32x4 gg[4], bb[4];
#pragma unroll
    for (int c = 0; c < 4; ++c) { gg[c] = *(const f32x4*)(lg + l16 * 16 + 4 * c); bb[c] = *(const f32x4*)(lb + l16 * 16 + 4 * c); }
#pragma unroll 2
    for (int r4 = gw; r4 < nrows / 4; r4 += NGW) {
        const int r = 4 * r4 + tq;
        f32x4 x[4];
#pragma unroll
        for (int c = 0; c < 4; ++c) x[c] = *(const f32x4*)(CV + (size_t)r * 256 + l16 * 16 + 4 * c);
        float s = 0.f;
#pragma unroll
        for (int c = 0; c < 4; ++c) s += (x[c].x + x[c].y) + (x[c].z + x[c].w);
        ROW_SUM16(s);
        const float mu = s * (1.0f / 256.0f); float vs = 0.f;
#pragma unroll
        for (int c = 0; c < 4; ++c) { x[c] = x[c] - mu; vs += (x[c].x * x[c].x + x[c].y * x[c].y) + (x[c].z * x[c].z + x[c].w * x[c].w); }
        ROW_SUM16(vs);
        const float rs = 1.0f / sqrtf(vs * (1.0f / 256.0f) + EPS);
        unsigned o[8];
#pragma unroll
        for (int c = 0; c < 4; ++c) { f32x4 y = x[c] * rs * gg[c] + bb[c];
            y.x *= fsigmoid(y.x); y.y *= fsigmoid(y.y); y.z *= fsigmoid(y.z); y.w *= fsigmoid(y.w);
            o[2 * c] = cvtpk(y.x, y.y); o[2 * c + 1] = cvtpk(y.z, y.w); }
        bf16* yp = Y + (size_t)r * D + 768 + l16 * 16;
        *(v4u*)yp = (v4u){o[0], o[1], o[2], o[3]}; *(v4u*)(yp + 8) = (v4u){o[4], o[5], o[6], o[7]};
    }
}
constexpr int N_PHASES = 18;
#ifndef MK_ONE_LAUNCH
#define MK_ONE_LAUNCH 0
#endif
#ifndef PH_MASK
#define PH_MASK 0x3ff
#endif
#ifndef REP_MASK
#define REP_MASK 0
#endif
#ifndef SUBREP
#define SUBREP 0
#endif
#define SUBREPS(b) ((((SUBREP) >> (b)) & 1) + 1)
#define PH_EN(b) (((PH_MASK) >> (b)) & 1)

__global__ void __launch_bounds__(NTHREADS, 2) fwd_kernel(Args args) {
    extern __shared__ __attribute__((aligned(16))) unsigned char lds_raw[];
    LAS unsigned char* lds = (LAS unsigned char*)lds_raw;
    const int G = gridDim.x;
    unsigned char* ws = args.ws;
    volatile LAS unsigned* MISC = (volatile LAS unsigned*)(lds + MISC_OFF);
    for (int u = threadIdx.x; u < (LDS_BYTES - RING_BYTES) / 4; u += NTHREADS) ((LAS unsigned*)(lds + RING_BYTES))[u] = 0u;
    __syncthreads();
    XcdBarrier bar; bar.bar = (unsigned*)(ws + WS_CTL) + 4096; bar.x = 0; bar.st = nullptr;
    const int lo = args.ph_lo, hi = args.ph_hi;
    if (hi - lo > 1) bar = xcd_barrier_post((unsigned*)(ws + WS_CTL) + 4096, MISC + 8);
#define IN(k) (lo <= (k) && (k) < hi)
#define SEAM(k) do { if (IN(k) && IN((k) + 1)) xcd_barrier(bar); } while (0)

#pragma unroll 1
    for (int ph = lo; ph < hi; ++ph) {
#if REP_MASK
#pragma unroll 1
      for (int rep = 0; rep < ((ph >= 1 && ph <= 16 && (((REP_MASK) >> ((ph - 1) & 7)) & 1)) ? 2 : 1); ++rep) {
#else
      {
#endif
        int tid = threadIdx.x; asm volatile("" : "+v"(tid));
        const int lane = tid & 63, wave = __builtin_amdgcn_readfirstlane(tid >> 6);
        if (ph == 0) { if (PH_EN(8)) phase_prologue(args, lds, G, tid, lane, wave); }
        else if (ph == N_PHASES - 1) { if (PH_EN(9)) phase_final(args.out, args.in[I_FG], G, lane, wave); }
        else {
            const int l = (ph - 1) >> 3, k = (ph - 1) & 7;
            {
            const bool last = (l == DEPTH - 1);
            const int mrest = last ? ML : MT;
            const float* modl = (const float*)(ws + WS_MOD) + (size_t)l * 17 * MODW;
            const unsigned char* wl = ws + WS_W + (size_t)l * W_LAYER;
            if (k == 0 && PH_EN(0)) {
                phase_norm(l == 0 ? args.in[I_X] : args.out, l == 0 ? args.in[I_CTX] : (const float*)(ws + WS_XC), (bf16*)(ws + WS_A), args.in[I_N1G] + l * D, modl, 0, MT, G, lane, wave);
            } else if (k == 1 && PH_EN(1)) {
                pg8::Gemm g{(const bf16*)(ws + WS_A), (const bf16*)(wl + WO_IN), MT, NIN, D}; pg8::StaticOrder S; S.init(MT, NIN, G, (int)blockIdx.x);
                pg8::EpiIn E{ws + WS_P, (const float*)(ws + WS_BIN) + l * NIN};
                pg8::gemm_phase<pg8::EpiIn, pg8::StaticOrder, true, true>(lds, g, S, E, tid);
            } else if (k == 2 && PH_EN(2)) {
                for (int rp = 0; rp < SUBREPS(0); ++rp)
                for (int it = blockIdx.x; it < 256; it += G)
                    mlstm_state_item((const bf16*)(ws + WS_K), (const bf16*)(ws + WS_V), (const float*)(ws + WS_GT), (bf16*)(ws + WS_CT), (float*)(ws + WS_NS), (float*)(ws + WS_TAB), it, !last, lds, tid);
                const int nch = mrest / 128;
                for (int rp = 0; rp < SUBREPS(1); ++rp)
                for (int it = blockIdx.x; it < nch; it += G)
                    sgu_item_mfma((const bf16*)(ws + WS_Z), args.in[I_SLG] + l * 256, args.in[I_SLB] + l * 256, (const bf16*)(ws + WS_SWB) + (size_t)l * 4 * 128 * 128, args.in[I_SB] + l * 4 * 128, (bf16*)(ws + WS_Y), it, lds, tid);
                { int tid2 = tid; asm volatile("" : "+v"(tid2)); const int lane2 = tid2 & 63, wave2 = __builtin_amdgcn_readfirstlane(tid2 >> 6);
                  const int ncv = last ? 2048 : 2304;
#pragma unroll 1
                  for (int rp = 0; rp < SUBREPS(2); ++rp)
#pragma unroll 1
                  for (int it = blockIdx.x * NWAVES + wave2; it < ncv; it += G * NWAVES)
                      conv_wave_item((const bf16*)(ws + WS_YC), args.in[I_CW] + l * 31 * 256, args.in[I_CB] + l * 256, (float*)(ws + WS_CV), it, lane2); }
            } else if (k == 3 && PH_EN(3)) {
                for (int rp = 0; rp < SUBREPS(3); ++rp)
                mlstm_out_phase((const bf16*)(ws + WS_Q), (const bf16*)(ws + WS_K), (const bf16*)(ws + WS_V), (const bf16*)(ws + WS_OG), (const bf16*)(ws + WS_CT), (const float*)(ws + WS_NS), (const float*)(ws + WS_TAB),
                                args.in[I_MG] + l * HW, (bf16*)(ws + WS_Y), last ? 2 : 0, G, lds, tid);
                for (int rp = 0; rp < SUBREPS(4); ++rp)
                conv_finalize((const float*)(ws + WS_CV), args.in[I_CLG] + l * 256, args.in[I_CLB] + l * 256, (bf16*)(ws + WS_Y), mrest, G, tid);
            } else if (k == 4 && PH_EN(4)) {
                pg8::Gemm g{(const bf16*)(ws + WS_Y), (const bf16*)(wl + WO_OUT), mrest, D, D}; pg8::StaticOrder S; S.init(mrest, D, G, (int)blockIdx.x);
                pg8::EpiRes E{l == 0 ? args.in[I_X] : args.out, args.out, l == 0 ? args.in[I_CTX] : (const float*)(ws + WS_XC), (float*)(ws + WS_XC), modl + 2 * D, ML};
                pg8::gemm_phase<pg8::EpiRes, pg8::StaticOrder, true, true>(lds, g, S, E, tid);
            } else if (k == 5 && PH_EN(5)) {
                phase_norm(args.out, (const float*)(ws + WS_XC), (bf16*)(ws + WS_A), args.in[I_N2G] + l * D, modl, 3 * D, mrest, G, lane, wave);
            } else if (k == 6 && PH_EN(6)) {
                pg8::Gemm g{(const bf16*)(ws + WS_A), (const bf16*)(wl + WO_GU), mrest, NGU, D}; pg8::StaticOrder S; S.init(mrest, NGU, G, (int)blockIdx.x);
                pg8::EpiGU E{(bf16*)(ws + WS_H)};
                pg8::gemm_phase<pg8::EpiGU, pg8::StaticOrder, true, true>(lds, g, S, E, tid);
            } else if (PH_EN(7)) {
                pg8::Gemm g{(const bf16*)(ws + WS_H), (const bf16*)(wl + WO_DOWN), mrest, D, FF}; pg8::StaticOrder S; S.init(mrest, D, G, (int)blockIdx.x);
                pg8::EpiRes E{args.out, args.out, (const float*)(ws + WS_XC), (float*)(ws + WS_XC), modl + 5 * D, ML};
                pg8::gemm_phase<pg8::EpiRes, pg8::StaticOrder, true, true>(lds, g, S, E, tid);
            }
            }
        }
      }
        if (ph + 1 < hi) xcd_barrier(bar);
    }
#undef IN
#undef SEAM
}

extern "C" void kernel_launch(void* const* d_in, const int* in_sizes, int n_in, void* d_out, int out_size, void* d_ws, size_t ws_size, hipStream_t stream) {
    static int grid = 0;
    if (grid == 0) {
        if (n_in != 23 || in_sizes[0] != ML * D || out_size != ML * D || ws_size < WS_END) {
            fprintf(stderr, "kernel_launch: unexpected problem (n_in %d, in0 %d, out %d, ws %zu < %zu); nothing launched\n", n_in, n_in > 0 ? in_sizes[0] : -1, out_size, ws_size, (size_t)WS_END); grid = -1; return; }
        int dev = 0, cus = 0, per_cu = 0;
        if (hipGetDevice(&dev) != hipSuccess || hipDeviceGetAttribute(&cus, hipDeviceAttributeMultiprocessorCount, dev) != hipSuccess) { grid = -1; return; }
        if (hipFuncSetAttribute((const void*)fwd_kernel, hipFuncAttributeMaxDynamicSharedMemorySize, LDS_BYTES) != hipSuccess) { fprintf(stderr, "kernel_launch: hipFuncSetAttribute failed\n"); grid = -1; return; }
        if (hipOccupancyMaxActiveBlocksPerMultiprocessor(&per_cu, (const void*)fwd_kernel, NTHREADS, LDS_BYTES) != hipSuccess || per_cu < 1) {
            fprintf(stderr, "kernel_launch: occupancy query reports %d blocks per CU\n", per_cu); per_cu = 1; }
        (void)hipGetLastError();
        grid = cus;
    }
    if (grid < 0) return;
    if (hipMemsetAsync((char*)d_ws + WS_CTL, 0, ZERO_BYTES, stream) != hipSuccess) { fprintf(stderr, "kernel_launch: memset failed\n"); return; }
    Args a{};
    for (int i = 0; i < 23; ++i) a.in[i] = (const float*)d_in[i];
    a.out = (float*)d_out; a.ws = (unsigned char*)d_ws;
#if MK_ONE_LAUNCH
    a.ph_lo = 0; a.ph_hi = N_PHASES;
    hipLaunchKernelGGL(fwd_kernel, dim3(grid), dim3(NTHREADS), LDS_BYTES, stream, a);
#else
    for (int p = 0; p < N_PHASES; ++p) { a.ph_lo = p; a.ph_hi = p + 1; hipLaunchKernelGGL(fwd_kernel, dim3(grid), dim3(NTHREADS), LDS_BYTES, stream, a); }
#endif
    const hipError_t le = hipPeekAtLastError();
    if (le != hipSuccess) fprintf(stderr, "kernel_launch: launch failed: %s\n", hipGetErrorName(le));
}
```

Baseline: 2.604 ms.

## Defer RMSNorm into GEMM epilogues by folding modulation into weights and shifts

The residual GEMM epilogues now also write a gain-scaled bf16 copy of the updated stream and accumulate per-row sums of squares with atomics. The following projection GEMMs apply the rsqrt scale and precomputed per-sample shift vectors in their epilogue. This removes the separate norm phases and their grid barriers. The change also adds a gemv-based prologue that precomputes the shifts, an ordering that schedules last-layer input-projection tiles specially, an LDS-transposed residual epilogue, a smaller WGM group size, and minor barrier and prefetch reordering in mlstm_out. The cost is extra epilogue work, atomics, more LDS, and changed numerics, since bf16 rounding now happens before normalisation.

Result: faster. 2.498 ms (-4.1%).

```diff
diff --git a/kernel.hip b/kernel.hip
--- a/kernel.hip
+++ b/kernel.hip
@@ -10,7 +10,7 @@
 typedef short bf16x8 __attribute__((ext_vector_type(8)));
 typedef float f32x4 __attribute__((ext_vector_type(4)));
 typedef unsigned u32x4 __attribute__((ext_vector_type(4)));
-constexpr int BM = 256, BK = 64, HALF = 128, HTB = HALF * BK * 2  , STAGE_BYTES = 8 * HTB, NXCD = 8, WGM = 8;
+constexpr int BM = 256, BK = 64, HALF = 128, HTB = HALF * BK * 2  , STAGE_BYTES = 8 * HTB, NXCD = 8, WGM = 4;
 
 __host__ __device__ __forceinline__ int lds_byte(int r, int c) { const int st = (r >> 4) * 2 + (c >> 5), rr = r & 15, cc = c & 31, ob = rr * 64 + cc * 2; return st * 1024 + (ob ^ (((ob >> 9) & 1) << 5)); }
 __host__ __device__ __forceinline__ void stage_rc(int b, int& R, int& C) { const int st = b / 1024, sb = b % 1024, swz = sb ^ (((sb >> 9) & 1) << 5); R = (st >> 1) * 16 + swz / 64; C = (st & 1) * 32 + (swz % 64) / 2; }
@@ -153,6 +153,19 @@
 }
 }
 namespace pg8 {
+struct InLastOrder {
+    StaticOrder main; int G, c;
+    int ntail;
+    __device__ void init(bool last, int G_, int c_) { main.init((last ? 128 : 144) * BM, 13 * BM, G_, c_); G = G_; c = c_; ntail = last ? 80 : 0; }
+    __device__ bool next(int i, Unit& u) const {
+        const long L = (long)i * G + c;
+        if (L < main.nwg) return main.next(i, u);
+        const int e = (int)(L - main.nwg); if (e >= ntail) return false;
+        const int q = e % 5; u.pm = 128 + e / 5; u.pn = q < 4 ? 2 + q : 12; return true;
+    }
+    __device__ __forceinline__ void a_ready(const Unit&) const {}
+    __device__ __forceinline__ void done(const Unit&) const {}
+};
 __device__ __forceinline__ u32x4 pack8(const f32x4& v0, const f32x4& v1) { u32x4 w; w.x = cvt_pk_bf16(v0[0], v0[1]); w.y = cvt_pk_bf16(v0[2], v0[3]); w.z = cvt_pk_bf16(v1[0], v1[1]); w.w = cvt_pk_bf16(v1[2], v1[3]); return w; }
 __device__ __forceinline__ float sigm(float x) { return __builtin_amdgcn_rcpf(1.0f + __expf(-x)); }
 __device__ __forceinline__ f32x4 sigm4(const f32x4& v) { return (f32x4){sigm(v[0]), sigm(v[1]), sigm(v[2]), sigm(v[3])}; }
@@ -161,14 +174,20 @@
 
 struct EpiIn {
     static constexpr bool PERM = true, AFTER_DRAIN = false;
-    unsigned char* P; const float* bias;
+    unsigned char* P; const float* bias; int bstride; const float* ss;
     __device__ __forceinline__ void operator()(const f32x4 (&acc)[2][2][4][2], const Unit& u, int wr, int wc, int fr, int fq) const {
         const int pn = u.pn, row0 = u.pm * BM + wr * 64 + fr, cl = wc * 32 + 8 * fq;
+        const float* bp = bias + (size_t)(u.pm < 128 ? (u.pm >> 3) : 16) * bstride;
         f32x4 bv[2][2];
 #pragma unroll
         for (int bj = 0; bj < 2; ++bj)
 #pragma unroll
-            for (int n = 0; n < 2; ++n) bv[bj][n] = *(const f32x4*)(bias + pn * BM + bj * HALF + cl + 4 * n);
+            for (int n = 0; n < 2; ++n) bv[bj][n] = *(const f32x4*)(bp + pn * BM + bj * HALF + cl + 4 * n);
+        float rsc[2][4];
+#pragma unroll
+        for (int ai = 0; ai < 2; ++ai)
+#pragma unroll
+            for (int m = 0; m < 4; ++m) rsc[ai][m] = ss ? 1.0f / sqrtf(ss[row0 + ai * HALF + m * 16] * (1.0f / 1024.0f) + 1e-6f) : 1.0f;
         if (pn < 10) {
             bf16_t* base = (bf16_t*)(P + (size_t)(pn >> 1) * (36u << 20));
             const float sc = (pn >= 2 && pn < 4) ? 0.08838834764831845f : 1.0f;
@@ -179,7 +198,7 @@
 #pragma unroll
                 for (int m = 0; m < 4; ++m) { bf16_t* rowp = base + (size_t)(row0 + ai * HALF + m * 16) * 512 + dcol;
 #pragma unroll
-                    for (int bj = 0; bj < 2; ++bj) { f32x4 v0 = acc[ai][bj][m][0] + bv[bj][0], v1 = acc[ai][bj][m][1] + bv[bj][1];
+                    for (int bj = 0; bj < 2; ++bj) { f32x4 v0 = acc[ai][bj][m][0] * rsc[ai][m] + bv[bj][0], v1 = acc[ai][bj][m][1] * rsc[ai][m] + bv[bj][1];
                         if (act == 1) { v0 = sigm4(v0); v1 = sigm4(v1); } else if (act == 2) { v0 = gelu4(v0); v1 = gelu4(v1); } else { v0 = v0 * sc; v1 = v1 * sc; }
                         *(u32x4*)(rowp + bj * HALF) = pack8(v0, v1); } }
         } else if (pn < 12) {
@@ -188,8 +207,8 @@
             for (int ai = 0; ai < 2; ++ai)
 #pragma unroll
                 for (int m = 0; m < 4; ++m) { bf16_t* rowp = (bf16_t*)(P + (size_t)5 * (36u << 20)) + (size_t)(row0 + ai * HALF + m * 16) * 256 + dcol;
-                    const f32x4 a0 = acc[ai][0][m][0] + bv[0][0], a1 = acc[ai][0][m][1] + bv[0][1];
-                    const f32x4 g0 = sigm4(acc[ai][1][m][0] + bv[1][0]), g1 = sigm4(acc[ai][1][m][1] + bv[1][1]);
+                    const f32x4 a0 = acc[ai][0][m][0] * rsc[ai][m] + bv[0][0], a1 = acc[ai][0][m][1] * rsc[ai][m] + bv[0][1];
+                    const f32x4 g0 = sigm4(acc[ai][1][m][0] * rsc[ai][m] + bv[1][0]), g1 = sigm4(acc[ai][1][m][1] * rsc[ai][m] + bv[1][1]);
                     *(u32x4*)rowp = pack8(a0 * g0, a1 * g1); }
         } else {
             if (wc == 0 && fq < 2) {
@@ -197,7 +216,7 @@
                 for (int ai = 0; ai < 2; ++ai)
 #pragma unroll
                     for (int m = 0; m < 4; ++m) { float* rowp = (float*)(P + (size_t)5 * (36u << 20) + (18u << 20)) + (size_t)(row0 + ai * HALF + m * 16) * 16 + 8 * fq;
-                        *(f32x4*)rowp = acc[ai][0][m][0] + bv[0][0]; *(f32x4*)(rowp + 4) = acc[ai][0][m][1] + bv[0][1]; }
+                        *(f32x4*)rowp = acc[ai][0][m][0] * rsc[ai][m] + bv[0][0]; *(f32x4*)(rowp + 4) = acc[ai][0][m][1] * rsc[ai][m] + bv[0][1]; }
             }
         }
     }
@@ -205,41 +224,73 @@
 
 struct EpiGU {
     static constexpr bool PERM = true, AFTER_DRAIN = false;
-    bf16_t* H;
+    bf16_t* H; const float* ss; const float* shb;
     __device__ __forceinline__ void operator()(const f32x4 (&acc)[2][2][4][2], const Unit& u, int wr, int wc, int fr, int fq) const {
-        const int row0 = u.pm * BM + wr * 64 + fr, dcol = u.pn * HALF + wc * 32 + 8 * fq;
+        const int row0 = u.pm * BM + wr * 64 + fr, cl = wc * 32 + 8 * fq, dcol = u.pn * HALF + cl;
+        f32x4 sg0 = {0.f, 0.f, 0.f, 0.f}, sg1 = sg0, su0 = sg0, su1 = sg0;
+        if (shb) { const float* sp = shb + (size_t)(u.pm < 128 ? (u.pm >> 3) : 16) * 5632 + u.pn * BM + cl; sg0 = *(const f32x4*)sp; sg1 = *(const f32x4*)(sp + 4); su0 = *(const f32x4*)(sp + HALF); su1 = *(const f32x4*)(sp + HALF + 4); }
 #pragma unroll
         for (int ai = 0; ai < 2; ++ai)
 #pragma unroll
-            for (int m = 0; m < 4; ++m) { bf16_t* rowp = H + (size_t)(row0 + ai * HALF + m * 16) * 2816 + dcol;
-                const f32x4 g0 = acc[ai][0][m][0], g1 = acc[ai][0][m][1];
-                *(u32x4*)rowp = pack8(g0 * sigm4(g0) * acc[ai][1][m][0], g1 * sigm4(g1) * acc[ai][1][m][1]); }
+            for (int m = 0; m < 4; ++m) { const int row = row0 + ai * HALF + m * 16; bf16_t* rowp = H + (size_t)row * 2816 + dcol;
+                const float rs = ss ? 1.0f / sqrtf(ss[row] * (1.0f / 1024.0f) + 1e-6f) : 1.0f;
+                const f32x4 g0 = acc[ai][0][m][0] * rs + sg0, g1 = acc[ai][0][m][1] * rs + sg1;
+                *(u32x4*)rowp = pack8(g0 * sigm4(g0) * (acc[ai][1][m][0] * rs + su0), g1 * sigm4(g1) * (acc[ai][1][m][1] * rs + su1)); }
     }
 };
 
-struct EpiRes {
+template <bool WA2> struct EpiRes {
     static constexpr bool PERM = false, AFTER_DRAIN = false;
     const float* baseL; float* outL; const float* baseC; float* outC; const float* gate; int nlat;
+    bf16_t* A2; const float* gs; float* ss;
+    PG8_LAS unsigned char* xl;
     __device__ __forceinline__ void operator()(const f32x4 (&acc)[2][2][4][2], const Unit& u, int wr, int wc, int fr, int fq) const {
         const int trow = u.pm * BM; const bool lat = trow < nlat;
-        const float* base = lat ? baseL + (size_t)trow * 1024 : baseC + (size_t)(trow - nlat) * 1024;
-        float* out = lat ? outL + (size_t)trow * 1024 : outC + (size_t)(trow - nlat) * 1024;
-        const float* gv = gate + (size_t)(lat ? (trow >> 11) : 16) * 6144;
-        const int r0 = wr * 64 + fr, col0 = u.pn * BM + wc * 32 + 4 * fq;
-        f32x4 g[2][2];
-#pragma unroll
-        for (int bj = 0; bj < 2; ++bj)
-#pragma unroll
-            for (int n = 0; n < 2; ++n) g[bj][n] = *(const f32x4*)(gv + col0 + bj * HALF + n * 16);
-#pragma unroll
-        for (int ai = 0; ai < 2; ++ai)
-#pragma unroll
-            for (int m = 0; m < 4; ++m) { const size_t off = (size_t)(r0 + ai * HALF + m * 16) * 1024 + col0;
-#pragma unroll
-                for (int bj = 0; bj < 2; ++bj)
-#pragma unroll
-                    for (int n = 0; n < 2; ++n) { const f32x4 b = *(const f32x4*)(base + off + bj * HALF + n * 16);
-                        *(f32x4*)(out + off + bj * HALF + n * 16) = b + g[bj][n] * acc[ai][bj][m][n]; } }
+        const char* base = (const char*)(lat ? baseL + (size_t)trow * 1024 : baseC + (size_t)(trow - nlat) * 1024);
+        char* out = (char*)(lat ? outL + (size_t)trow * 1024 : outC + (size_t)(trow - nlat) * 1024);
+        char* ap = (char*)(A2 + (size_t)trow * 1024);
+        const int mrow = lat ? (trow >> 11) : 16;
+        const float* gv = gate + (size_t)mrow * 6144; const float* gsv = gs + (size_t)mrow * 1024;
+        PG8_LAS float* sl = (PG8_LAS float*)(xl + (wr * 4 + wc) * 2304);
+        const int lane = fr + 16 * fq, rr = lane >> 3, cq = lane & 7;
+        const int colm = u.pn * BM + wc * 32 + 4 * fq;
+        const int colr = u.pn * BM + wc * 32 + 4 * cq;
+        f32x4 g[2][2], gsc[2];
+#pragma unroll
+        for (int bj = 0; bj < 2; ++bj) { gsc[bj] = WA2 ? *(const f32x4*)(gsv + colr + bj * HALF) : (f32x4){0.f, 0.f, 0.f, 0.f};
+#pragma unroll
+            for (int n = 0; n < 2; ++n) g[bj][n] = *(const f32x4*)(gv + colm + bj * HALF + n * 16); }
+        const unsigned lo = (unsigned)((wr * 64 + rr) * 1024 + colr) * 4u;
+        f32x4 bv[2][2][2];
+#define ER_LOAD(gi) do { _Pragma("unroll") for (int bj = 0; bj < 2; ++bj) _Pragma("unroll") for (int ps = 0; ps < 2; ++ps) \
+            bv[(gi) & 1][bj][ps] = *(const f32x4*)(base + (size_t)(lo + (unsigned)(((((gi) >> 2) * HALF + ((gi) & 3) * 16 + 8 * ps) * 1024 + bj * HALF) * 4))); } while (0)
+        ER_LOAD(0);
+#pragma unroll
+        for (int gi = 0; gi < 8; ++gi) { const int ai = gi >> 2, m = gi & 3;
+            float q0 = 0.f, q1 = 0.f;
+            f32x4 o[2][2];
+#pragma unroll
+            for (int bj = 0; bj < 2; ++bj) {
+                *(PG8_LAS f32x4*)(sl + fr * 36 + 4 * fq) = g[bj][0] * acc[ai][bj][m][0]; *(PG8_LAS f32x4*)(sl + fr * 36 + 16 + 4 * fq) = g[bj][1] * acc[ai][bj][m][1];
+                o[bj][0] = bv[gi & 1][bj][0] + *(const PG8_LAS f32x4*)(sl + rr * 36 + 4 * cq); o[bj][1] = bv[gi & 1][bj][1] + *(const PG8_LAS f32x4*)(sl + (rr + 8) * 36 + 4 * cq);
+            }
+            asm volatile("" ::: "memory");
+            if (gi < 7) ER_LOAD(gi + 1);
+            asm volatile("" ::: "memory");
+#pragma unroll
+            for (int bj = 0; bj < 2; ++bj)
+#pragma unroll
+                for (int ps = 0; ps < 2; ++ps) { const unsigned off = lo + (unsigned)((((ai * HALF + m * 16 + 8 * ps) * 1024) + bj * HALF) * 4); const f32x4 v = o[bj][ps];
+                    *(f32x4*)(out + (size_t)off) = v;
+                    if (WA2) { const float qq = (v[0] * v[0] + v[1] * v[1]) + (v[2] * v[2] + v[3] * v[3]); if (ps) q1 += qq; else q0 += qq; const f32x4 a = v * gsc[bj];
+                        typedef unsigned u32x2v __attribute__((ext_vector_type(2))); u32x2v w; w.x = cvt_pk_bf16(a[0], a[1]); w.y = cvt_pk_bf16(a[2], a[3]);
+                        *(u32x2v*)(ap + (size_t)(off >> 1)) = w; } }
+            if (WA2) {
+                q0 += __shfl_xor(q0, 1); q0 += __shfl_xor(q0, 2); q0 += __shfl_xor(q0, 4); q1 += __shfl_xor(q1, 1); q1 += __shfl_xor(q1, 2); q1 += __shfl_xor(q1, 4);
+                if (cq == 0) { float* sp = ss + trow + wr * 64 + ai * HALF + m * 16 + rr; atomicAdd(sp, q0); atomicAdd(sp + 8, q1); } }
+            asm volatile("" ::: "memory");
+        }
+#undef ER_LOAD
     }
 };
 }
@@ -254,24 +305,28 @@
 constexpr size_t MiB = 1u << 20;
 constexpr size_t WS_CTL = 0;
 constexpr size_t WS_MOD = 1 * MiB;
-constexpr size_t ZERO_BYTES = 2 * MiB;
-constexpr size_t WS_BIN = 2 * MiB;
-constexpr size_t WS_W = 3 * MiB, W_LAYER = 25 * MiB;
+constexpr size_t WS_SHGU = 2 * MiB;
+constexpr size_t WS_SHIN = 2 * MiB + 768 * 1024;
+constexpr size_t WS_SS = 3 * MiB;
+constexpr size_t ZERO_BYTES = 3 * MiB + 512 * 1024;
+constexpr size_t WS_BIN = 3 * MiB + 512 * 1024;
+constexpr size_t WS_SWB = WS_BIN + 65536;
+constexpr size_t WS_GS = 4 * MiB;
+constexpr size_t WS_W = 5 * MiB, W_LAYER = 25 * MiB;
 constexpr size_t WO_IN = 0, WO_OUT = 6 * MiB + 512 * 1024, WO_GU = WO_OUT + 2 * MiB, WO_DOWN = WO_GU + 11 * MiB;
-constexpr size_t WS_XC = 53 * MiB;
-constexpr size_t WS_A = 69 * MiB;
-constexpr size_t WS_P = 141 * MiB;
+constexpr size_t WS_XC = 55 * MiB;
+constexpr size_t WS_A = 71 * MiB;
+constexpr size_t WS_P = 143 * MiB;
 constexpr size_t WS_Q = WS_P, WS_K = WS_Q + 36 * MiB, WS_V = WS_K + 36 * MiB, WS_OG = WS_V + 36 * MiB, WS_Z = WS_OG + 36 * MiB, WS_YC = WS_Z + 36 * MiB, WS_GT = WS_YC + 18 * MiB;
 constexpr size_t WS_H = WS_P;
-constexpr size_t WS_Y = 342 * MiB;
+constexpr size_t WS_Y = 344 * MiB;
 constexpr size_t WS_CT = WS_A;
 constexpr size_t WS_NS = 454 * MiB, WS_TAB = 460 * MiB;
-constexpr size_t WS_SWB = 2 * MiB + 65536;
 constexpr size_t WS_CV = 418 * MiB;
 constexpr size_t WS_END = 486 * MiB;
-static_assert(WS_GT + (size_t)MT * 16 * 4 <= WS_Y && WS_H + (size_t)MT * FF * 2 <= WS_Y && WS_W + 2 * W_LAYER <= WS_XC && WO_DOWN + (size_t)D * FF * 2 <= W_LAYER, "ws map");
-
-constexpr int RING_BYTES = 131072, MISC_OFF = RING_BYTES + 320, LDS_BYTES = 147456;
+static_assert(WS_GT + (size_t)MT * 16 * 4 <= WS_Y && WS_H + (size_t)MT * FF * 2 <= WS_Y && WS_W + 2 * W_LAYER <= WS_XC && WO_DOWN + (size_t)D * FF * 2 <= W_LAYER && WS_Y + (size_t)MT * D * 2 <= WS_CV && WS_SS + 3 * (size_t)MT * 4 <= ZERO_BYTES && WS_SHIN + 17 * (size_t)NIN * 4 <= WS_SS && WS_SHGU + 2 * 17 * (size_t)NGU * 4 <= WS_SHIN && WS_GS + 4 * 17 * 1024 * 4 <= WS_W, "ws map");
+
+constexpr int RING_BYTES = 131072, MISC_OFF = RING_BYTES + 320, LDS_BYTES = 151552;
 
 #define GAS __attribute__((address_space(1)))
 #define LAS __attribute__((address_space(3)))
@@ -388,6 +443,30 @@
     LDS_WAIT(); asm volatile("" ::: "memory");
 }
 
+__device__ __forceinline__ void gemv17_cols(const LAS float* SL, LAS float* RED, const float* W, int N, int j0, int tid) {
+    const int lane = tid & 63, wave = __builtin_amdgcn_readfirstlane(tid >> 6);
+    const int j = j0 + lane; const bool ok = j < N;
+    float acc[17];
+#pragma unroll
+    for (int r = 0; r < 17; ++r) acc[r] = 0.f;
+    const float* wp = W + (size_t)(wave * 128) * N + (ok ? j : 0);
+    const LAS float* sp = SL + wave * 128 * 20;
+#pragma unroll 8
+    for (int k = 0; k < 128; ++k) { const float w = ok ? wp[(size_t)k * N] : 0.f;
+        const LAS f32x4* s4 = (const LAS f32x4*)(sp + k * 20);
+        const f32x4 a = s4[0], b = s4[1], c = s4[2], d = s4[3]; const float e = sp[k * 20 + 16];
+        acc[0] += a.x * w; acc[1] += a.y * w; acc[2] += a.z * w; acc[3] += a.w * w; acc[4] += b.x * w; acc[5] += b.y * w; acc[6] += b.z * w; acc[7] += b.w * w;
+        acc[8] += c.x * w; acc[9] += c.y * w; acc[10] += c.z * w; acc[11] += c.w * w; acc[12] += d.x * w; acc[13] += d.y * w; acc[14] += d.z * w; acc[15] += d.w * w; acc[16] += e * w; }
+#pragma unroll
+    for (int r = 0; r < 17; ++r) RED[(wave * 17 + r) * 64 + lane] = acc[r];
+}
+__device__ __forceinline__ float gemv17_sum(const LAS float* RED, int e) {
+    float s = 0.f;
+#pragma unroll
+    for (int w = 0; w < 8; ++w) s += RED[w * 17 * 64 + e];
+    return s;
+}
+
 __device__ __forceinline__ void phase_prologue(const Args& a, LAS unsigned char* lds, int G, int tid, int lane, int wave) {
     unsigned char* ws = a.ws;
     LAS float* scr = (LAS float*)(lds + wave * 16384);
@@ -412,26 +491,46 @@
         ((float*)(ws + WS_BIN))[e] = s >= 0 ? a.in[I_BIN][l * NIN_O + s] : 0.f; }
     for (int e = blockIdx.x * NTHREADS + tid; e < 2 * 4 * 128 * 128; e += G * NTHREADS) ((bf16*)(ws + WS_SWB))[e] = (bf16)f2bf(a.in[I_SW][e]);
     __syncthreads();
-    LAS float* sl = (LAS float*)lds;
+    LAS float* SL = (LAS float*)lds; LAS float* RED = SL + 1024 * 20;
     float* MOD = (float*)(ws + WS_MOD);
-    for (int it = blockIdx.x; it < 2 * 12 * 16; it += G) {
-        const int l = it / 192, jb = (it % 192) / 16, ks = it % 16;
-        for (int e = tid; e < 17 * 64; e += NTHREADS) { const int r = e >> 6, k = e & 63; const float cv = r < 16 ? a.in[I_C][r * D + ks * 64 + k] : a.in[I_CCTX][ks * 64 + k]; sl[e] = cv * fsigmoid(cv); }
+    bool filled = false;
+    for (int it = blockIdx.x; it < 2 * 96; it += G) {
+        const int l = it / 96, j0 = (it % 96) * 64;
+        if (!filled) { for (int e = tid; e < 17 * 1024; e += NTHREADS) { const int r = e >> 10, k = e & 1023; const float cv = r < 16 ? a.in[I_C][r * D + k] : a.in[I_CCTX][k]; SL[k * 20 + r] = cv * fsigmoid(cv); } filled = true; }
         __syncthreads();
-        const int j = jb * 512 + tid;
-        float acc[17];
-#pragma unroll
-        for (int r = 0; r < 17; ++r) acc[r] = 0.f;
-        const float* wp = a.in[I_WMOD] + (size_t)l * D * MODW + (size_t)(ks * 64) * MODW + j;
-#pragma unroll 4
-        for (int k = 0; k < 64; ++k) { const float w = wp[(size_t)k * MODW];
-#pragma unroll
-            for (int r = 0; r < 17; ++r) acc[r] += sl[r * 64 + k] * w; }
-        const float bm = ks == 0 ? a.in[I_BMOD][l * MODW + j] : 0.f;
-#pragma unroll
-        for (int r = 0; r < 17; ++r) atomicAdd(MOD + (size_t)(l * 17 + r) * MODW + j, acc[r] + bm);
+        gemv17_cols(SL, RED, a.in[I_WMOD] + (size_t)l * D * MODW, MODW, j0, tid);
         __syncthreads();
-    }
+        for (int e = tid; e < 17 * 64; e += NTHREADS) { const int r = e >> 6, j = j0 + (e & 63); MOD[(size_t)(l * 17 + r) * MODW + j] = gemv17_sum(RED, e) + a.in[I_BMOD][l * MODW + j]; }
+    }
+    __syncthreads();
+}
+
+__device__ __forceinline__ int wgu_dst_col(int c) { const int half = c >= FF ? 1 : 0, cc = c - half * FF; return (cc >> 7) * 256 + half * 128 + (cc & 127); }
+__device__ __forceinline__ int win_dst_col(int c) {
+    if (c < 2048) return c;
+    if (c < 2064) return 3072 + (c - 2048);
+    if (c < 2576) return c - 16;
+    const int cc = c - 2576, half = cc >> 8, w = cc & 255; return 2560 + (w >> 7) * 256 + half * 128 + (w & 127);
+}
+__device__ __forceinline__ void phase_shifts(const Args& a, LAS unsigned char* lds, int G, int tid) {
+    unsigned char* ws = a.ws; const float* MOD = (const float*)(ws + WS_MOD);
+    for (int e = blockIdx.x * NTHREADS + tid; e < 2 * 2 * 17 * 1024; e += G * NTHREADS) { const int l = e / (2 * 17 * 1024), w = (e / (17 * 1024)) & 1, r = (e >> 10) % 17, c = e & 1023;
+        ((float*)(ws + WS_GS))[e] = (w ? a.in[I_N2G] : a.in[I_N1G])[l * D + c] * (1.0f + MOD[(size_t)(l * 17 + r) * MODW + (w ? 4 : 1) * D + c]); }
+    LAS float* SL = (LAS float*)lds; LAS float* RED = SL + 1024 * 20;
+    for (int it = blockIdx.x; it < 176 + 49; it += G) {
+        const bool gu = it < 176; const int l = gu ? it / 88 : 1, j0 = gu ? (it % 88) * 64 : (it - 176) * 64;
+        const int shoff = gu ? 3 * D : 0, Nsrc = gu ? NGU : NIN_O;
+        __syncthreads();
+        for (int e = tid; e < 17 * 1024; e += NTHREADS) { const int r = e >> 10, k = e & 1023; SL[k * 20 + r] = MOD[(size_t)(l * 17 + r) * MODW + shoff + k]; }
+        __syncthreads();
+        gemv17_cols(SL, RED, gu ? a.in[I_WGU] + (size_t)l * D * NGU : a.in[I_WIN] + (size_t)D * NIN_O, Nsrc, j0, tid);
+        __syncthreads();
+        for (int e = tid; e < 17 * 64; e += NTHREADS) { const int r = e >> 6, j = j0 + (e & 63);
+            if (j < Nsrc) { const float v = gemv17_sum(RED, e);
+                if (gu) ((float*)(ws + WS_SHGU))[(size_t)(l * 17 + r) * NGU + wgu_dst_col(j)] = v;
+                else ((float*)(ws + WS_SHIN))[(size_t)r * NIN + win_dst_col(j)] = v + a.in[I_BIN][NIN_O + j]; } }
+    }
+    __syncthreads();
 }
 
 __device__ __forceinline__ void phase_norm(const float* xl, const float* xc, bf16* A, const float* g, const float* mod, int sh_off, int nrows, int G, int lane, int wave) {
@@ -624,31 +723,37 @@
 #define ROW_SUM16(x) do { x += dpp_f(x, 0x121); x += dpp_f(x, 0x122); x += dpp_f(x, 0x124); x += dpp_f(x, 0x128); } while (0)
 __device__ __forceinline__ int swz_off(int row, int chunk) { return row * 256 + 16 * (chunk ^ (((row & 3) << 2) | ((row >> 2) & 3))); }
 
+#define LDS_BARRIER() do { asm volatile("s_waitcnt lgkmcnt(0)" ::: "memory"); __builtin_amdgcn_s_barrier(); asm volatile("" ::: "memory"); } while (0)
 #define ST_LOAD(kr, vr, jj) do { const int row0_ = chunk_row0(b, chunk_of_step((jj), dir)); \
         _Pragma("unroll") for (int i = 0; i < 4; ++i) { const int pc = tid + NTHREADS * i; kr[i] = *(const v4u*)(K + (size_t)(row0_ + (pc >> 4)) * HW + h * 128 + (pc & 15) * 8); } \
         _Pragma("unroll") for (int i = 0; i < 2; ++i) { const int pc = tid + NTHREADS * i; vr[i] = *(const v4u*)(V + (size_t)(row0_ + (pc >> 3)) * HW + h * 128 + dvh * 64 + (pc & 7) * 8); } } while (0)
 #define ST_WRITE(kr, vr, jj) do { LAS unsigned char* Kn = Kimg + ((jj) & 1) * 32768; LAS unsigned char* Vn = Vimg + ((jj) & 1) * 16384; \
         _Pragma("unroll") for (int i = 0; i < 4; ++i) { const int pc = tid + NTHREADS * i; *(LAS v4u*)(Kn + pc * 16) = kr[i]; } \
-        _Pragma("unroll") for (int i = 0; i < 2; ++i) { const int pc = tid + NTHREADS * i, s_ = pc >> 3; *(LAS v4u*)(Vn + pc * 16) = scale8(vr[i], kap[(jj) * 128 + (dir ? 127 - s_ : s_)]); } } while (0)
+        _Pragma("unroll") for (int i = 0; i < 2; ++i) { const int pc = tid + NTHREADS * i, s_ = pc >> 3; *(LAS v4u*)(Vn + pc * 16) = scale8(vr[i], kpn[(jj) * 128 + s_]); } } while (0)
 #define ST_STEP(j, krL, vrL, krW, vrW) do { \
-        __syncthreads(); \
+        LDS_BARRIER(); \
         const int a = chunk_of_step((j), dir); \
         if ((j) + 2 < 18) ST_LOAD(krL, vrL, (j) + 2); \
         if (a >= 2 || store_ctx) { \
             bf16* cp = CT + ((size_t)(seq * 18 + a) * 128 + dvh * 64 + dvt * 32 + r) * 128 + dkt * 32 + 4 * hh; \
             _Pragma("unroll") for (int g = 0; g < 4; ++g) { v2u o; o.x = cvtpk(acc[4 * g], acc[4 * g + 1]); o.y = cvtpk(acc[4 * g + 2], acc[4 * g + 3]); *(v2u*)(cp + 8 * g) = o; } \
-            if (dvh == 0) NS[(size_t)(seq * 18 + a) * 512 + tid] = nn; } \
+            if (dvh == 0 && dvt == 0) NS[(size_t)(seq * 18 + a) * 256 + hh * 128 + dkt * 32 + r] = nn; } \
         const float delta = cs[64 + (j)]; \
         _Pragma("unroll") for (int i = 0; i < 16; ++i) acc[i] *= delta; \
         const LAS unsigned char* Kb = Kimg + ((j) & 1) * 32768; const LAS unsigned char* Vb = Vimg + ((j) & 1) * 16384; \
+        bf16x8_t Af[8], Bf[8]; \
         _Pragma("unroll") for (int ks = 0; ks < 8; ++ks) { \
             const LAS unsigned char* ka = Kb + (16 * ks + 8 * hh + q) * 256 + 2 * (32 * dkt + 16 * blk + 4 * p); \
             const LAS unsigned char* va = Vb + (16 * ks + 8 * hh + q) * 128 + 2 * (32 * dvt + 16 * blk + 4 * p); \
-            const bf16x8_t A = cat8(tr16(ka), tr16(ka + 4 * 256)), B = cat8(tr16(va), tr16(va + 4 * 128)); \
-            acc = MFMA32(A, B, acc); } \
-        if (dvh == 0) { float s_ = 0.f; const int sq = tid >> 7, dk = tid & 127; \
-            _Pragma("unroll 8") for (int t = 32 * sq; t < 32 * sq + 32; ++t) s_ += kap[(j) * 128 + (dir ? 127 - t : t)] * bf2f(*(const LAS unsigned short*)(Kb + t * 256 + dk * 2)); \
+            Af[ks] = cat8(tr16(ka), tr16(ka + 4 * 256)); Bf[ks] = cat8(tr16(va), tr16(va + 4 * 128)); } \
+        f32x16 acc2; _Pragma("unroll") for (int i = 0; i < 16; ++i) acc2[i] = 0.f; \
+        _Pragma("unroll") for (int ks = 0; ks < 8; ks += 2) { acc = MFMA32(Af[ks], Bf[ks], acc); acc2 = MFMA32(Af[ks + 1], Bf[ks + 1], acc2); } \
+        if (dvh == 0 && dvt == 0) { float s_ = 0.f;        \
+            _Pragma("unroll") for (int ks = 0; ks < 8; ++ks) { const LAS f32x4* kp4 = (const LAS f32x4*)(kpn + (j) * 128 + 16 * ks + 8 * hh); const f32x4 k0 = kp4[0], k1 = kp4[1]; \
+                s_ += k0.x * bf2f((unsigned short)Af[ks][0]) + k0.y * bf2f((unsigned short)Af[ks][1]) + k0.z * bf2f((unsigned short)Af[ks][2]) + k0.w * bf2f((unsigned short)Af[ks][3]) \
+                    + k1.x * bf2f((unsigned short)Af[ks][4]) + k1.y * bf2f((unsigned short)Af[ks][5]) + k1.z * bf2f((unsigned short)Af[ks][6]) + k1.w * bf2f((unsigned short)Af[ks][7]); } \
             nn = delta * nn + s_; } \
+        _Pragma("unroll") for (int i = 0; i < 16; ++i) acc[i] += acc2[i]; \
         if ((j) + 1 < 18) ST_WRITE(krW, vrW, (j) + 1); \
     } while (0)
 __device__ __forceinline__ void mlstm_state_item(const bf16* K, const bf16* V, const float* GT, bf16* CT, float* NS, float* TAB, int item, bool store_ctx, LAS unsigned char* lds, int tid) {
@@ -682,11 +787,18 @@
         for (int j = 0; j <= tid; ++j) { mp = m; Ml = fmaxf(m, cs[32 + j]); m = cs[j] + Ml; }
         cs[64 + tid] = __expf(mp - Ml); cs[96 + tid] = Ml; cs[128 + tid] = mp; }
     __syncthreads();
-    for (int e = tid; e < 2304; e += NTHREADS) { const int j = e >> 7, tau = e & 127;
-        const float g = gb[e], pm = ib[e], bb = kap[e], mp = cs[128 + j], M = fmaxf(mp, pm);
-        if (dvh == 0) { const int a = chunk_of_step(j, dir), t = dir ? 127 - tau : tau; float* tp = TAB + (size_t)(seq * 18 + a) * 512 + t;
-            tp[0] = g; tp[128] = M; tp[256] = __expf(mp - M); tp[384] = __expf(-(bb + M)); }
-        kap[e] = __expf(g - cs[96 + j]); }
+    float kv[5];
+#pragma unroll
+    for (int i = 0; i < 5; ++i) { const int e = tid + NTHREADS * i; kv[i] = 0.f;
+        if (e < 2304) { const int j = e >> 7, tau = e & 127;
+            const float g = gb[e], pm = ib[e], bb = kap[e], mp = cs[128 + j], M = fmaxf(mp, pm);
+            if (dvh == 0) { const int a = chunk_of_step(j, dir), t = dir ? 127 - tau : tau; float* tp = TAB + (size_t)(seq * 18 + a) * 512 + t;
+                tp[0] = g; tp[128] = M; tp[256] = __expf(mp - M); tp[384] = __expf(-(bb + M)); }
+            kv[i] = __expf(g - cs[96 + j]); } }
+    __syncthreads();
+    LAS float* kpn = gb;
+#pragma unroll
+    for (int i = 0; i < 5; ++i) { const int e = tid + NTHREADS * i; if (e < 2304) { const int j = e >> 7, tau = e & 127; kpn[j * 128 + (dir ? 127 - tau : tau)] = kv[i]; } }
     __syncthreads();
 
     const int r = lane & 31, hh = lane >> 5, i16 = lane & 15, q = i16 >> 2, p = i16 & 3, blk = (lane >> 4) & 1;
@@ -780,7 +892,7 @@
 #define OUT_PREFETCH(item_) do { const int bh_ = (item_) / na, a_ = abase + (item_) % na, b_ = bh_ >> 2, h_ = bh_ & 3, row0_ = chunk_row0(b_, a_), sq_ = (b_ * 4 + h_) * 2; \
         _Pragma("unroll") for (int i = 0; i < 4; ++i) { const int pc = tid + NTHREADS * i; const size_t go = (size_t)(row0_ + (pc >> 4)) * HW + h_ * 128 + (pc & 15) * 8; kr[i] = *(const v4u*)(K + go); vr[i] = *(const v4u*)(V + go); } \
         if (tid < 256) tabr = *(const v4u*)(TAB + (size_t)((sq_ + (tid >> 7)) * 18 + a_) * 512 + (tid & 127) * 4); \
-        else { const int e_ = tid - 256; const float* np_ = NS + (size_t)((sq_ + (e_ >> 7)) * 18 + a_) * 512 + (e_ & 127); nsr[0] = np_[0]; nsr[1] = np_[128]; nsr[2] = np_[256]; nsr[3] = np_[384]; } } while (0)
+        else { const int e_ = tid - 256; const float* np_ = NS + (size_t)((sq_ + (e_ >> 7)) * 18 + a_) * 256 + (e_ & 127); nsr[0] = np_[0]; nsr[1] = np_[128]; nsr[2] = 0.f; nsr[3] = 0.f; } } while (0)
     OUT_PREFETCH(it);
 #pragma unroll 1
     for (;;) {
@@ -802,10 +914,12 @@
         for (int st = 0; st < 4; ++st)
 #pragma unroll
             for (int i = 0; i < 16; ++i) S[st][i] = 0.f;
+        int la = lane; asm volatile("" : "+v"(la));
+        const int ra = la & 31, ha = la >> 5;
 #pragma unroll
         for (int ks = 0; ks < 8; ++ks) {
 #pragma unroll
-            for (int st = 0; st < 4; ++st) { const bf16x8_t A = *(const LAS bf16x8_t*)(Kimg + swz_off(32 * st + r, 2 * ks + hh)); S[st] = MFMA32(A, qf[ks], S[st]); }
+            for (int st = 0; st < 4; ++st) { const bf16x8_t A = *(const LAS bf16x8_t*)(Kimg + swz_off(32 * st + ra, 2 * ks + ha)); S[st] = MFMA32(A, qf[ks], S[st]); }
             __builtin_amdgcn_sched_barrier(0); }
         { const unsigned char* cfp = (const unsigned char*)(CT + (size_t)(seqf * 18 + a) * 16384); const unsigned char* cbp = (const unsigned char*)(CT + (size_t)(seqb * 18 + a) * 16384);
 #pragma unroll
@@ -830,23 +944,25 @@
         }
         __builtin_amdgcn_sched_barrier(0);
         const int itn = it + G; const bool more = itn < nitems;
-        if (more) OUT_PREFETCH(itn);
         bf16x8_t qf2[8];
 #pragma unroll
         for (int ks = 0; ks < 8; ++ks) qf2[ks] = *(const bf16x8_t*)(Q + (size_t)(row0 + t) * HW + h * 128 + 16 * ks + 8 * hh);
         __syncthreads();
+        if (more) OUT_PREFETCH(itn);
         f32x16 Hc[2];
 #pragma unroll
         for (int d = 0; d < 2; ++d)
 #pragma unroll
             for (int i = 0; i < 16; ++i) Hc[d][i] = 0.f;
+        int lb_ = lane; asm volatile("" : "+v"(lb_));
+        const int hb = lb_ >> 5, qb = (lb_ & 15) >> 2, pb_ = lb_ & 3, blkb = (lb_ >> 4) & 1;
 #pragma unroll
         for (int d = 0; d < 2; ++d) { const int dvt = 2 * dh + d;
 #pragma unroll
             for (int st = 0; st < 4; ++st)
 #pragma unroll
-                for (int sp = 0; sp < 2; ++sp) { const int vrow = 32 * st + 16 * sp + 4 * hh + q, vch = 4 * dvt + 2 * blk + (p >> 1);
-                    const bf16x8_t A = cat8(tr16(Vimg + swz_off(vrow, vch) + 8 * (p & 1)), tr16(Vimg + swz_off(vrow + 8, vch) + 8 * (p & 1))); Hc[d] = MFMA32(A, pb[st][sp], Hc[d]); if (sp) __builtin_amdgcn_sched_barrier(0); } }
+                for (int sp = 0; sp < 2; ++sp) { const int vrow = 32 * st + 16 * sp + 4 * hb + qb, vch = 4 * dvt + 2 * blkb + (pb_ >> 1);
+                    const bf16x8_t A = cat8(tr16(Vimg + swz_off(vrow, vch) + 8 * (pb_ & 1)), tr16(Vimg + swz_off(vrow + 8, vch) + 8 * (pb_ & 1))); Hc[d] = MFMA32(A, pb[st][sp], Hc[d]); if (sp) __builtin_amdgcn_sched_barrier(0); } }
         v2u ogr[2][4];
 #pragma unroll
         for (int d = 0; d < 2; ++d)
@@ -855,6 +971,7 @@
         __builtin_amdgcn_sched_barrier(0);
 #pragma unroll
         for (int dd = 0; dd < 2; ++dd) {
+            int lc = lane; asm volatile("" : "+v"(lc)); const int rc = lc & 31, hc = lc >> 5;
             const float sfac = dd ? sfb : sff; const LAS unsigned char* Cimg = dd ? Cb : Cf;
             bf16x8_t qs[8];
 #pragma unroll
@@ -865,7 +982,7 @@
 #pragma unroll
             for (int d = 0; d < 2; ++d) { const int dvt = 2 * dh + d;
 #pragma unroll
-                for (int ks = 0; ks < 8; ++ks) { const bf16x8_t A = *(const LAS bf16x8_t*)(Cimg + swz_off(32 * dvt + r, 2 * ks + hh)); Hc[d] = MFMA32(A, qs[ks], Hc[d]); if (ks & 1) __builtin_amdgcn_sched_barrier(0); } }
+                for (int ks = 0; ks < 8; ++ks) { const bf16x8_t A = *(const LAS bf16x8_t*)(Cimg + swz_off(32 * dvt + rc, 2 * ks + hc)); Hc[d] = MFMA32(A, qs[ks], Hc[d]); if (ks & 1) __builtin_amdgcn_sched_barrier(0); } }
         }
         __builtin_amdgcn_sched_barrier(0);
         float ss = 0.f;
@@ -875,7 +992,7 @@
             for (int i = 0; i < 16; ++i) ss += Hc[d][i] * Hc[d][i];
         ss += lane_get(ss, lane ^ 32);
         if (hh == 0) SSQ[dh * 128 + t] = ss;
-        __syncthreads();
+        LDS_BARRIER();
         const float rr = 1.0f / sqrtf((SSQ[t] + SSQ[128 + t]) * (1.0f / 128.0f) + EPS);
 #pragma unroll
         for (int d = 0; d < 2; ++d)
@@ -1015,6 +1132,9 @@
 #endif
 #ifndef REP_MASK
 #define REP_MASK 0
+#endif
+#ifndef DEFER
+#define DEFER 1
 #endif
 #ifndef SUBREP
 #define SUBREP 0
@@ -1050,6 +1170,7 @@
         else if (ph == N_PHASES - 1) { if (PH_EN(9)) phase_final(args.out, args.in[I_FG], G, lane, wave); }
         else {
             const int l = (ph - 1) >> 3, k = (ph - 1) & 7;
+            if (DEFER && (k == 5 || (k == 0 && l == 1))) continue;
             {
             const bool last = (l == DEPTH - 1);
             const int mrest = last ? ML : MT;
@@ -1057,10 +1178,12 @@
             const unsigned char* wl = ws + WS_W + (size_t)l * W_LAYER;
             if (k == 0 && PH_EN(0)) {
                 phase_norm(l == 0 ? args.in[I_X] : args.out, l == 0 ? args.in[I_CTX] : (const float*)(ws + WS_XC), (bf16*)(ws + WS_A), args.in[I_N1G] + l * D, modl, 0, MT, G, lane, wave);
+                if (DEFER) phase_shifts(args, lds, G, tid);
             } else if (k == 1 && PH_EN(1)) {
-                pg8::Gemm g{(const bf16*)(ws + WS_A), (const bf16*)(wl + WO_IN), MT, NIN, D}; pg8::StaticOrder S; S.init(MT, NIN, G, (int)blockIdx.x);
-                pg8::EpiIn E{ws + WS_P, (const float*)(ws + WS_BIN) + l * NIN};
-                pg8::gemm_phase<pg8::EpiIn, pg8::StaticOrder, true, true>(lds, g, S, E, tid);
+                int tk1 = tid; asm volatile("" : "+v"(tk1));
+                pg8::Gemm g{(const bf16*)(ws + WS_A), (const bf16*)(wl + WO_IN), MT, NIN, D}; pg8::InLastOrder S; S.init(last, G, (int)blockIdx.x);
+                pg8::EpiIn E{ws + WS_P, (!DEFER || l == 0) ? (const float*)(ws + WS_BIN) + l * NIN : (const float*)(ws + WS_SHIN), (!DEFER || l == 0) ? 0 : NIN, (!DEFER || l == 0) ? nullptr : (const float*)(ws + WS_SS) + 2 * MT};
+                pg8::gemm_phase<pg8::EpiIn, pg8::InLastOrder, true, true>(lds, g, S, E, tk1);
             } else if (k == 2 && PH_EN(2)) {
                 for (int rp = 0; rp < SUBREPS(0); ++rp)
                 for (int it = blockIdx.x; it < 256; it += G)
@@ -1083,19 +1206,24 @@
                 for (int rp = 0; rp < SUBREPS(4); ++rp)
                 conv_finalize((const float*)(ws + WS_CV), args.in[I_CLG] + l * 256, args.in[I_CLB] + l * 256, (bf16*)(ws + WS_Y), mrest, G, tid);
             } else if (k == 4 && PH_EN(4)) {
+                int tk2 = tid; asm volatile("" : "+v"(tk2));
                 pg8::Gemm g{(const bf16*)(ws + WS_Y), (const bf16*)(wl + WO_OUT), mrest, D, D}; pg8::StaticOrder S; S.init(mrest, D, G, (int)blockIdx.x);
-                pg8::EpiRes E{l == 0 ? args.in[I_X] : args.out, args.out, l == 0 ? args.in[I_CTX] : (const float*)(ws + WS_XC), (float*)(ws + WS_XC), modl + 2 * D, ML};
-                pg8::gemm_phase<pg8::EpiRes, pg8::StaticOrder, true, true>(lds, g, S, E, tid);
+                pg8::EpiRes<DEFER != 0> E{l == 0 ? args.in[I_X] : args.out, args.out, l == 0 ? args.in[I_CTX] : (const float*)(ws + WS_XC), (float*)(ws + WS_XC), modl + 2 * D, ML,
+                              (bf16*)(ws + WS_A), (const float*)(ws + WS_GS) + (size_t)((l * 2 + 1) * 17) * 1024, (float*)(ws + WS_SS) + (size_t)l * MT, lds + MX_OFF};
+                pg8::gemm_phase<pg8::EpiRes<DEFER != 0>, pg8::StaticOrder, true, true>(lds, g, S, E, tk2);
             } else if (k == 5 && PH_EN(5)) {
                 phase_norm(args.out, (const float*)(ws + WS_XC), (bf16*)(ws + WS_A), args.in[I_N2G] + l * D, modl, 3 * D, mrest, G, lane, wave);
             } else if (k == 6 && PH_EN(6)) {
+                int tk3 = tid; asm volatile("" : "+v"(tk3));
                 pg8::Gemm g{(const bf16*)(ws + WS_A), (const bf16*)(wl + WO_GU), mrest, NGU, D}; pg8::StaticOrder S; S.init(mrest, NGU, G, (int)blockIdx.x);
-                pg8::EpiGU E{(bf16*)(ws + WS_H)};
-                pg8::gemm_phase<pg8::EpiGU, pg8::StaticOrder, true, true>(lds, g, S, E, tid);
+                pg8::EpiGU E{(bf16*)(ws + WS_H), DEFER ? (const float*)(ws + WS_SS) + (size_t)l * MT : nullptr, DEFER ? (const float*)(ws + WS_SHGU) + (size_t)l * 17 * NGU : nullptr};
+                pg8::gemm_phase<pg8::EpiGU, pg8::StaticOrder, true, true>(lds, g, S, E, tk3);
             } else if (PH_EN(7)) {
+                int tk4 = tid; asm volatile("" : "+v"(tk4));
                 pg8::Gemm g{(const bf16*)(ws + WS_H), (const bf16*)(wl + WO_DOWN), mrest, D, FF}; pg8::StaticOrder S; S.init(mrest, D, G, (int)blockIdx.x);
-                pg8::EpiRes E{args.out, args.out, (const float*)(ws + WS_XC), (float*)(ws + WS_XC), modl + 5 * D, ML};
-                pg8::gemm_phase<pg8::EpiRes, pg8::StaticOrder, true, true>(lds, g, S, E, tid);
+                pg8::EpiRes<DEFER != 0> E{args.out, args.out, (const float*)(ws + WS_XC), (float*)(ws + WS_XC), modl + 5 * D, ML,
+                              (bf16*)(ws + WS_A), (const float*)(ws + WS_GS) + (size_t)(2 * 17) * 1024, (float*)(ws + WS_SS) + 2 * (size_t)MT, lds + MX_OFF};
+                pg8::gemm_phase<pg8::EpiRes<DEFER != 0>, pg8::StaticOrder, true, true>(lds, g, S, E, tk4);
             }
             }
         }
```
